# Kernel tuning notes

Measured on AMD Instinct MI355X. Metric: run time of the kernel, lower is better.

## Reference

```python
"""One inference step of a 2-layer hybrid decoder trunk (Diff-attention + Conformer-conv / S5) with sandwich RMSNorm, ALiBi and 16 Hymba-style meta tokens.

Layer 0 (even): one combined input projection -> [differential attention (8 heads, ALiBi) | Conformer conv module (GLU -> causal depthwise conv w=31 -> channel LayerNorm -> swish)] -> concat -> one output projection.
Layer 1 (odd): S5-style grouped complex-diagonal SSM (128 groups of 16 channels, 64 complex states each, ZOH, associative scan) -> Re(C h) + D u -> GELU + half-GLU -> output projection.
Every layer: x += post_norm(mixer(pre_norm(x))); x += post_norm(SwiGLU(pre_norm(x))).

Inputs: x_prompt (BATCH, SEQ, D_MODEL), x_sample (DEC_BATCH, DEC_SEQ, D_MODEL),
  cache_k (N_EVEN, N_POOL, PAGE_SIZE, N_DH, 2, DK), cache_v (N_EVEN, N_POOL, PAGE_SIZE, N_DH, DV),
  state_conv (N_EVEN, DEC_BATCH, CONV_W-1, D_CONV), state_ssm_re / state_ssm_im (N_ODD, DEC_BATCH, N_SSM_GROUPS, SSM_P),
  page_table (DEC_BATCH, N_PAGES) int32, then weights.
Returns (y_prompt (BATCH, SEQ, D), y_sample (DEC_BATCH, DEC_SEQ, D),
  k_prompt (N_EVEN, BATCH, SEQ+16, N_DH, 2, DK), v_prompt (N_EVEN, BATCH, SEQ+16, N_DH, DV),
  k_sample (N_EVEN, DEC_BATCH, DEC_SEQ, N_DH, 2, DK), v_sample (N_EVEN, DEC_BATCH, DEC_SEQ, N_DH, DV),
  conv_prompt (N_EVEN, BATCH, CONV_W-1, D_CONV), conv_sample (N_EVEN, DEC_BATCH, CONV_W-1, D_CONV),
  ssm_re_prompt, ssm_im_prompt (N_ODD, BATCH, G, P), ssm_re_sample, ssm_im_sample (N_ODD, DEC_BATCH, G, P)).
"""
import math
import jax, jax.numpy as jnp
from jax import lax

D_MODEL = 2048
BATCH = 4
SEQ = 2048
DEPTH = 2
DEC_BATCH = 8
DEC_SEQ = 4
PAST_LEN = 16384
PAGE_SIZE = 128

N_META = 16
N_EVEN = (DEPTH + 1) // 2
N_ODD = DEPTH // 2
D_ATT = D_MODEL // 2
N_DH = 8
DK = D_ATT // N_DH // 2
DV = 2 * DK
D_CONV = D_MODEL - D_ATT
CONV_W = 31
Q_BLOCK = 128
D_SSM = D_MODEL
SSM_GROUP = 16
N_SSM_GROUPS = D_SSM // SSM_GROUP
SSM_P = 64
D_FF = ((8 * D_MODEL // 3 + 255) // 256) * 256
EPS = 1e-6


def rms_norm(x, g):
    xf = x.astype(jnp.float32)
    y = xf * lax.rsqrt(jnp.mean(xf * xf, axis=-1, keepdims=True) + EPS)
    return (y * g.astype(jnp.float32)).astype(x.dtype)


def layer_norm(x, g, b):
    xf = x.astype(jnp.float32)
    mu = jnp.mean(xf, axis=-1, keepdims=True)
    var = jnp.mean(jnp.square(xf - mu), axis=-1, keepdims=True)
    y = (xf - mu) * lax.rsqrt(var + EPS)
    return (y * g.astype(jnp.float32) + b.astype(jnp.float32)).astype(x.dtype)


def alibi_slopes(n):
    return jnp.array([2.0 ** (-8.0 * (i + 1) / n) for i in range(n)], dtype=jnp.float32)


def diff_attn_core(q, qpos, segs, lam):
    slopes = alibi_slopes(N_DH)
    qf = q.astype(jnp.float32) * (DK ** -0.5)
    scores = []
    for k, v, kpos in segs:
        s = jnp.einsum('bqhmd,bshmd->bhmqs', qf, k.astype(jnp.float32))
        dist = (qpos[:, None] - kpos[None, :]).astype(jnp.float32)
        s = s - slopes[None, :, None, None, None] * jnp.abs(dist)
        scores.append(jnp.where(dist >= 0, s, -jnp.inf))
    p = jax.nn.softmax(jnp.concatenate(scores, axis=-1), axis=-1)
    out = 0.0
    off = 0
    for k, v, kpos in segs:
        n = kpos.shape[0]
        out = out + jnp.einsum('bhmqs,bshe->bqhme', p[..., off:off + n], v.astype(jnp.float32))
        off += n
    return out[:, :, :, 0] - lam * out[:, :, :, 1]


def prompt_diff_attention(q, k, v, lam):
    B, T = q.shape[0], q.shape[1]
    n_blk = -(-T // Q_BLOCK)
    t_pad = n_blk * Q_BLOCK
    qb = jnp.pad(q, ((0, 0), (0, t_pad - T), (0, 0), (0, 0), (0, 0)))
    qb = qb.reshape(B, n_blk, Q_BLOCK, N_DH, 2, DK).swapaxes(0, 1)
    kpos = jnp.arange(T, dtype=jnp.int32)

    def one(args):
        q_blk, start = args
        qpos = start + jnp.arange(Q_BLOCK, dtype=jnp.int32)
        return diff_attn_core(q_blk, qpos, [(k, v, kpos)], lam)

    o = lax.map(one, (qb, jnp.arange(n_blk, dtype=jnp.int32) * Q_BLOCK))
    return o.swapaxes(0, 1).reshape(B, t_pad, N_DH, DV)[:, :T]


def causal_dwconv(g_ext, w, b):
    out = lax.conv_general_dilated(g_ext, w.astype(g_ext.dtype)[:, None, :], window_strides=(1,),
                                   padding='VALID', dimension_numbers=('NWC', 'WIO', 'NWC'),
                                   feature_group_count=g_ext.shape[-1])
    return out + b.astype(g_ext.dtype)


def even_mixer(h, e, prm, past, conv_prev):
    B, T, _ = h.shape
    proj = h @ prm['w_in_even'][e]
    q, k, v, cv, cg = jnp.split(proj, [D_ATT, 2 * D_ATT, 3 * D_ATT, 3 * D_ATT + D_CONV], axis=-1)
    q = q.reshape(B, T, N_DH, 2, DK)
    k = k.reshape(B, T, N_DH, 2, DK)
    v = v.reshape(B, T, N_DH, DV)
    lam_init = 0.8 - 0.6 * math.exp(-0.3 * (2 * e))
    lq = prm['lambda_q'][e].astype(jnp.float32)
    lk = prm['lambda_k'][e].astype(jnp.float32)
    lam = jnp.exp(jnp.sum(lq[0] * lk[0])) - jnp.exp(jnp.sum(lq[1] * lk[1])) + lam_init
    if past is None:
        o = prompt_diff_attention(q, k, v, lam)
    else:
        cache_k, cache_v, page_table = past
        past_len = page_table.shape[1] * PAGE_SIZE
        k_past = cache_k[e, page_table].reshape(B, past_len, N_DH, 2, DK)
        v_past = cache_v[e, page_table].reshape(B, past_len, N_DH, DV)
        qpos = past_len + jnp.arange(T, dtype=jnp.int32)
        o = diff_attn_core(q, qpos, [(k_past, v_past, jnp.arange(past_len, dtype=jnp.int32)), (k, v, qpos)], lam)
    o = (rms_norm(o, prm['subln_g'][e]) * (1.0 - lam_init)).reshape(B, T, D_ATT).astype(h.dtype)
    g = cv * jax.nn.sigmoid(cg)
    if conv_prev is None:
        conv_prev = jnp.zeros((B, CONV_W - 1, D_CONV), g.dtype)
    g_ext = jnp.concatenate([conv_prev.astype(g.dtype), g], axis=1)
    c = causal_dwconv(g_ext, prm['conv_w'][e], prm['conv_b'][e])
    c = jax.nn.silu(layer_norm(c, prm['conv_ln_g'][e], prm['conv_ln_b'][e]))
    y = jnp.concatenate([o, c], axis=-1) @ prm['w_out_even'][e]
    return y, k, v, g_ext[:, -(CONV_W - 1):]


def odd_mixer(h, o, prm, h0_re, h0_im):
    B, T, _ = h.shape
    f32 = jnp.float32
    u = (h @ prm['w_in_odd'][o]).reshape(B, T, N_SSM_GROUPS, SSM_GROUP).astype(f32)
    lam_c = lax.complex(prm['ssm_a_re'][o].astype(f32), prm['ssm_a_im'][o].astype(f32))
    dt = jnp.exp(prm['ssm_log_dt'][o].astype(f32))[:, None]
    abar = jnp.exp(lam_c * dt)
    coef = (abar - 1.0) / lam_c
    b_re = prm['ssm_b_re'][o].astype(f32)
    b_im = prm['ssm_b_im'][o].astype(f32)
    bb_re = coef.real[..., None] * b_re - coef.imag[..., None] * b_im
    bb_im = coef.real[..., None] * b_im + coef.imag[..., None] * b_re
    bu = lax.complex(jnp.einsum('gpc,btgc->btgp', bb_re, u), jnp.einsum('gpc,btgc->btgp', bb_im, u))
    h0 = lax.complex(h0_re.astype(f32), h0_im.astype(f32))
    bu = bu.at[:, 0].add(abar * h0)
    a_seq = jnp.broadcast_to(abar, (1, T, N_SSM_GROUPS, SSM_P))

    def comb(l, r):
        a1, b1 = l
        a2, b2 = r
        return (a1 * a2, a2 * b1 + b2)

    _, states = lax.associative_scan(comb, (a_seq, bu), axis=1)
    y = (jnp.einsum('gcp,btgp->btgc', prm['ssm_c_re'][o].astype(f32), states.real)
         - jnp.einsum('gcp,btgp->btgc', prm['ssm_c_im'][o].astype(f32), states.imag)
         + prm['ssm_d'][o].astype(f32) * u)
    y = jax.nn.gelu(y.reshape(B, T, D_SSM)).astype(h.dtype)
    y = y * jax.nn.sigmoid(y @ prm['w_glu'][o])
    last = states[:, -1]
    return y @ prm['w_out_odd'][o], last.real, last.imag


def swiglu(h, wg, wu, wd):
    return (jax.nn.silu(h @ wg) * (h @ wu)) @ wd


def run_trunk(x, prm, past, conv_prev, ssm_prev_re, ssm_prev_im):
    B = x.shape[0]
    ks, vs, convs, sres, sims = [], [], [], [], []
    for l in range(DEPTH):
        h = rms_norm(x, prm['norm_mix_pre'][l])
        if l % 2 == 0:
            e = l // 2
            cp = None if conv_prev is None else conv_prev[e]
            m, k, v, c = even_mixer(h, e, prm, past, cp)
            ks.append(k)
            vs.append(v)
            convs.append(c)
        else:
            o = l // 2
            if ssm_prev_re is None:
                h0r = jnp.zeros((B, N_SSM_GROUPS, SSM_P), jnp.float32)
                h0i = h0r
            else:
                h0r, h0i = ssm_prev_re[o], ssm_prev_im[o]
            m, sr, si = odd_mixer(h, o, prm, h0r, h0i)
            sres.append(sr.astype(x.dtype))
            sims.append(si.astype(x.dtype))
        x = x + rms_norm(m, prm['norm_mix_post'][l])
        h = rms_norm(x, prm['norm_ffn_pre'][l])
        f = swiglu(h, prm['w_ffn_gate'][l], prm['w_ffn_up'][l], prm['w_ffn_down'][l])
        x = x + rms_norm(f, prm['norm_ffn_post'][l])
    return x, jnp.stack(ks), jnp.stack(vs), jnp.stack(convs), jnp.stack(sres), jnp.stack(sims)


def setup_inputs(seed: int = 0) -> dict:
    key = jax.random.key(seed)
    keys = iter(jax.random.split(key, 48))
    f32 = jnp.float32

    def nrm(shape, scale):
        return jax.random.normal(next(keys), shape, f32) * scale

    n_pages = PAST_LEN // PAGE_SIZE
    n_used = DEC_BATCH * n_pages
    n_pool = (5 * n_used + 3) // 4
    G, P = N_SSM_GROUPS, SSM_P
    inp = {}
    inp['x_prompt'] = nrm((BATCH, SEQ, D_MODEL), 1.0)
    inp['x_sample'] = nrm((DEC_BATCH, DEC_SEQ, D_MODEL), 1.0)
    inp['cache_k'] = nrm((N_EVEN, n_pool, PAGE_SIZE, N_DH, 2, DK), 1.0)
    inp['cache_v'] = nrm((N_EVEN, n_pool, PAGE_SIZE, N_DH, DV), 1.0)
    inp['state_conv'] = nrm((N_EVEN, DEC_BATCH, CONV_W - 1, D_CONV), 0.5)
    inp['state_ssm_re'] = nrm((N_ODD, DEC_BATCH, G, P), 0.1)
    inp['state_ssm_im'] = nrm((N_ODD, DEC_BATCH, G, P), 0.1)
    perm = jax.random.permutation(next(keys), n_pool)[:n_used]
    inp['page_table'] = perm.reshape(DEC_BATCH, n_pages).astype(jnp.int32)
    inp['meta_tokens'] = nrm((N_META, D_MODEL), 1.0)
    inp['norm_mix_pre'] = 1.0 + nrm((DEPTH, D_MODEL), 0.02)
    inp['norm_mix_post'] = 1.0 + nrm((DEPTH, D_MODEL), 0.02)
    inp['norm_ffn_pre'] = 1.0 + nrm((DEPTH, D_MODEL), 0.02)
    inp['norm_ffn_post'] = 1.0 + nrm((DEPTH, D_MODEL), 0.02)
    inp['w_in_even'] = nrm((N_EVEN, D_MODEL, 3 * D_ATT + 2 * D_CONV), D_MODEL ** -0.5)
    inp['lambda_q'] = nrm((N_EVEN, 2, DK), 0.1)
    inp['lambda_k'] = nrm((N_EVEN, 2, DK), 0.1)
    inp['subln_g'] = 1.0 + nrm((N_EVEN, DV), 0.02)
    inp['conv_w'] = nrm((N_EVEN, CONV_W, D_CONV), CONV_W ** -0.5)
    inp['conv_b'] = nrm((N_EVEN, D_CONV), 0.01)
    inp['conv_ln_g'] = 1.0 + nrm((N_EVEN, D_CONV), 0.02)
    inp['conv_ln_b'] = nrm((N_EVEN, D_CONV), 0.01)
    inp['w_out_even'] = nrm((N_EVEN, D_ATT + D_CONV, D_MODEL), (D_ATT + D_CONV) ** -0.5)
    inp['w_in_odd'] = nrm((N_ODD, D_MODEL, D_SSM), D_MODEL ** -0.5)
    inp['ssm_a_re'] = -0.5 * jnp.exp(nrm((N_ODD, G, P), 0.1))
    inp['ssm_a_im'] = math.pi * jnp.arange(P, dtype=f32)[None, None, :] + nrm((N_ODD, G, P), 0.01)
    inp['ssm_b_re'] = nrm((N_ODD, G, P, SSM_GROUP), (2.0 * SSM_GROUP) ** -0.5)
    inp['ssm_b_im'] = nrm((N_ODD, G, P, SSM_GROUP), (2.0 * SSM_GROUP) ** -0.5)
    inp['ssm_c_re'] = nrm((N_ODD, G, SSM_GROUP, P), (2.0 * P) ** -0.5)
    inp['ssm_c_im'] = nrm((N_ODD, G, SSM_GROUP, P), (2.0 * P) ** -0.5)
    inp['ssm_d'] = nrm((N_ODD, G, SSM_GROUP), 1.0)
    inp['ssm_log_dt'] = jax.random.uniform(next(keys), (N_ODD, G), f32, math.log(1e-3), math.log(1e-1))
    inp['w_glu'] = nrm((N_ODD, D_SSM, D_SSM), D_SSM ** -0.5)
    inp['w_out_odd'] = nrm((N_ODD, D_SSM, D_MODEL), D_SSM ** -0.5)
    inp['w_ffn_gate'] = nrm((DEPTH, D_MODEL, D_FF), D_MODEL ** -0.5)
    inp['w_ffn_up'] = nrm((DEPTH, D_MODEL, D_FF), D_MODEL ** -0.5)
    inp['w_ffn_down'] = nrm((DEPTH, D_FF, D_MODEL), D_FF ** -0.5)
    return inp


def reference(x_prompt, x_sample, cache_k, cache_v, state_conv, state_ssm_re, state_ssm_im, page_table,
              meta_tokens, norm_mix_pre, norm_mix_post, norm_ffn_pre, norm_ffn_post,
              w_in_even, lambda_q, lambda_k, subln_g, conv_w, conv_b, conv_ln_g, conv_ln_b, w_out_even,
              w_in_odd, ssm_a_re, ssm_a_im, ssm_b_re, ssm_b_im, ssm_c_re, ssm_c_im, ssm_d, ssm_log_dt,
              w_glu, w_out_odd, w_ffn_gate, w_ffn_up, w_ffn_down):
    prm = dict(norm_mix_pre=norm_mix_pre, norm_mix_post=norm_mix_post, norm_ffn_pre=norm_ffn_pre,
               norm_ffn_post=norm_ffn_post, w_in_even=w_in_even, lambda_q=lambda_q, lambda_k=lambda_k,
               subln_g=subln_g, conv_w=conv_w, conv_b=conv_b, conv_ln_g=conv_ln_g, conv_ln_b=conv_ln_b,
               w_out_even=w_out_even, w_in_odd=w_in_odd, ssm_a_re=ssm_a_re, ssm_a_im=ssm_a_im,
               ssm_b_re=ssm_b_re, ssm_b_im=ssm_b_im, ssm_c_re=ssm_c_re, ssm_c_im=ssm_c_im, ssm_d=ssm_d,
               ssm_log_dt=ssm_log_dt, w_glu=w_glu, w_out_odd=w_out_odd, w_ffn_gate=w_ffn_gate,
               w_ffn_up=w_ffn_up, w_ffn_down=w_ffn_down)
    B = x_prompt.shape[0]
    meta = jnp.broadcast_to(meta_tokens.astype(x_prompt.dtype)[None], (B, N_META, x_prompt.shape[-1]))
    xp = jnp.concatenate([meta, x_prompt], axis=1)
    yp, k_prompt, v_prompt, conv_prompt, ssm_re_prompt, ssm_im_prompt = run_trunk(xp, prm, None, None, None, None)
    y_prompt = yp[:, N_META:]
    y_sample, k_sample, v_sample, conv_sample, ssm_re_sample, ssm_im_sample = run_trunk(
        x_sample, prm, (cache_k, cache_v, page_table), state_conv, state_ssm_re, state_ssm_im)
    return (y_prompt, y_sample, k_prompt, v_prompt, k_sample, v_sample, conv_prompt, conv_sample,
            ssm_re_prompt, ssm_im_prompt, ssm_re_sample, ssm_im_sample)
```

## Files before the change

kernel.hip:

```cpp
#ifndef HOST_EMU
#include <hip/hip_runtime.h>
#include <cstdio>
#include <cstdint>
#include <cmath>
#define LAS __attribute__((address_space(3)))
#define GAS __attribute__((address_space(1)))
typedef short bf16x8 __attribute__((ext_vector_type(8)));
typedef float f32x4 __attribute__((ext_vector_type(4)));
typedef float f32x2 __attribute__((ext_vector_type(2)));
typedef float f32x16 __attribute__((ext_vector_type(16)));
typedef unsigned u32x4 __attribute__((ext_vector_type(4)));
typedef unsigned u32x2 __attribute__((ext_vector_type(2)));
__device__ __forceinline__ float px_shfl_xor(float v, int m) { return __shfl_xor(v, m); }
__device__ __forceinline__ float px_shfl(float v, int src) { return __shfl(v, src); }
__device__ __forceinline__ int px_shfl_i(int v, int src) { return __shfl(v, src); }
__device__ __forceinline__ int px_readlane(int v, int src) { return __builtin_amdgcn_readlane(v, src); }
__device__ __forceinline__ int px_rfl(int v) { return __builtin_amdgcn_readfirstlane(v); }
__device__ __forceinline__ void px_wave_sync() { asm volatile("s_waitcnt lgkmcnt(0)" ::: "memory"); __builtin_amdgcn_wave_barrier(); }
__device__ __forceinline__ void px_block_sync() { __syncthreads(); }
__device__ __forceinline__ float px_exp2(float x) { return __builtin_amdgcn_exp2f(x); }
__device__ __forceinline__ float px_rcp(float x) { return __builtin_amdgcn_rcpf(x); }
__device__ __forceinline__ float px_rsq(float x) { return 1.0f / sqrtf(x); }
__device__ __forceinline__ void px_swap32(float a, float b, float& r0, float& r1) {
    auto rr = __builtin_amdgcn_permlane32_swap(__float_as_uint(a), __float_as_uint(b), false, false); r0 = __uint_as_float(rr[0]); r1 = __uint_as_float(rr[1]); }
__device__ __forceinline__ void px_swap16(float a, float b, float& r0, float& r1) {
    auto rr = __builtin_amdgcn_permlane16_swap(__float_as_uint(a), __float_as_uint(b), false, false); r0 = __uint_as_float(rr[0]); r1 = __uint_as_float(rr[1]); }
template <int CTRL> __device__ __forceinline__ float px_dpp(float x) { return __builtin_bit_cast(float, __builtin_amdgcn_mov_dpp(__builtin_bit_cast(int, x), CTRL, 0xf, 0xf, true)); }
__device__ __forceinline__ f32x4 px_mfma16(bf16x8 a, bf16x8 b, f32x4 c) { return __builtin_amdgcn_mfma_f32_16x16x32_bf16(a, b, c, 0, 0, 0); }
__device__ __forceinline__ f32x16 px_mfma32(bf16x8 a, bf16x8 b, f32x16 c) { return __builtin_amdgcn_mfma_f32_32x32x16_bf16(a, b, c, 0, 0, 0); }
typedef __bf16 px_bf16x2 __attribute__((ext_vector_type(2)));
__device__ __forceinline__ float px_dot2(unsigned k, unsigned q, float acc) { return __builtin_amdgcn_fdot2_f32_bf16(__builtin_bit_cast(px_bf16x2, k), __builtin_bit_cast(px_bf16x2, q), acc, false); }
template <class T> __device__ __forceinline__ T px_ntload(const T* p) { return __builtin_nontemporal_load(p); }
__device__ __forceinline__ u32x4 px_bufload16(const void* ubase, unsigned voff) {
    const __amdgpu_buffer_rsrc_t rs = __builtin_amdgcn_make_buffer_rsrc((void*)ubase, (short)0, 0x20000000, 0x00020000);
    return __builtin_amdgcn_raw_buffer_load_b128(rs, voff, 0, 2); }
#define PX_DYN_LDS(name) extern __shared__ __attribute__((aligned(16))) unsigned char name[]
__device__ __forceinline__ unsigned px_atomic_add(unsigned* p, unsigned v) { return __hip_atomic_fetch_add(p, v, __ATOMIC_RELAXED, __HIP_MEMORY_SCOPE_AGENT); }
__device__ __forceinline__ unsigned px_cvtpk(float lo, float hi) { f32x2 v = {lo, hi}; px_bf16x2 b = __builtin_convertvector(v, px_bf16x2); return __builtin_bit_cast(unsigned, b); }
#define EMU_UNIT_OK(u) true
#define PX_OPAQUE_S(x) asm volatile("" : "+s"(x))
#define PX_OPAQUE_V(x) asm volatile("" : "+v"(x))
__device__ __forceinline__ int px_lane_id() { int l; asm volatile("v_mbcnt_lo_u32_b32 %0, -1, 0\n\tv_mbcnt_hi_u32_b32 %0, -1, %0" : "=v"(l)); return l; }
#else
#define PX_OPAQUE_S(x) asm volatile("" : "+r"(x))
#define PX_OPAQUE_V(x) asm volatile("" : "+r"(x))
static inline u32x4 px_bufload16(const void* ubase, unsigned voff) { return *(const u32x4*)((const char*)ubase + voff); }
static inline int px_lane_id() { return g_cur->tid & 63; }
static inline unsigned px_cvtpk(float lo, float hi);
#define EMU_UNIT_OK(u) ((u) >= emu_unit_lo && (u) < emu_unit_hi)
#endif

typedef unsigned short bf16;
__device__ __forceinline__ unsigned f2bf(float f) { unsigned u = __builtin_bit_cast(unsigned, f); return (u + 0x7fffu + ((u >> 16) & 1u)) >> 16; }
__device__ __forceinline__ unsigned pk2(float lo, float hi) { return f2bf(lo) | (f2bf(hi) << 16); }
#ifdef HOST_EMU
static inline unsigned px_cvtpk(float lo, float hi) { return pk2(lo, hi); }
#endif
__device__ __forceinline__ float bf_lo(unsigned w) { return __builtin_bit_cast(float, w << 16); }
__device__ __forceinline__ float bf_hi(unsigned w) { return __builtin_bit_cast(float, w & 0xffff0000u); }
__device__ __forceinline__ float bf2f(bf16 b) { return __builtin_bit_cast(float, (unsigned)b << 16); }
__device__ __forceinline__ float sigmoidf_(float x) { return px_rcp(1.0f + px_exp2(-1.4426950408889634f * x)); }
__device__ __forceinline__ float siluf_(float x) { return x * sigmoidf_(x); }
__device__ __forceinline__ float gelu_tanh(float x) {
    const float u = 1.5957691216057308f * (x + 0.044715f * x * x * x); return x * sigmoidf_(u); }
__device__ __forceinline__ float wave_sum(float v) {
#pragma unroll
    for (int o = 1; o < 64; o <<= 1) v += px_shfl_xor(v, o);
    return v; }
__device__ __forceinline__ float wave_max(float v) {
#pragma unroll
    for (int o = 1; o < 64; o <<= 1) v = fmaxf(v, px_shfl_xor(v, o));
    return v; }

constexpr int DM = 2048, NBATCH = 4, SEQ = 2048, TFULL = 2064, MAIN = 8192, META0 = 8192, NMETA = 16, SMP0 = 8208, NSMP = 32, NREAL = 8240, MP = 8448;
constexpr int DFF = 5632, NGU = 2 * DFF, NIN0 = 5120, TPREF = 128, KROWS = TPREF + SEQ;
constexpr int NPAGE = 128, PAGE_TOK = 128, PASTLEN = 16384;
constexpr float EPSN = 1e-6f;
constexpr float QSCALE = 0.125f * 1.4426950408889634f;
constexpr size_t OFF_YP = 0, OFF_YS = OFF_YP + (size_t)NBATCH * SEQ * DM, OFF_KP = OFF_YS + (size_t)NSMP * DM, OFF_VP = OFF_KP + (size_t)NBATCH * TFULL * 1024,
                 OFF_KS = OFF_VP + (size_t)NBATCH * TFULL * 1024, OFF_VS = OFF_KS + (size_t)NSMP * 1024, OFF_CP = OFF_VS + (size_t)NSMP * 1024, OFF_CS = OFF_CP + (size_t)NBATCH * 30 * 1024,
                 OFF_SRP = OFF_CS + (size_t)8 * 30 * 1024, OFF_SIP = OFF_SRP + (size_t)NBATCH * 128 * 64, OFF_SRS = OFF_SIP + (size_t)NBATCH * 128 * 64, OFF_SIS = OFF_SRS + (size_t)8 * 128 * 64,
                 OUT_TOTAL = OFF_SIS + (size_t)8 * 128 * 64;
enum { I_XP = 0, I_XS, I_CK, I_CV, I_SCONV, I_SSRE, I_SSIM, I_PT, I_META, I_NMPRE, I_NMPOST, I_NFPRE, I_NFPOST, I_WIN0, I_LQ, I_LK, I_SUBG, I_CW, I_CB, I_CLG, I_CLB, I_WOUT0,
       I_WIN1, I_ARE, I_AIM, I_BRE, I_BIM, I_CRE, I_CIM, I_SD, I_LDT, I_WGLU, I_WOUT1, I_WG, I_WU, I_WD, N_IN };
constexpr size_t MiB = 1u << 20;
constexpr size_t WS_CTL = 0, CTL_ZERO_BYTES = 1 * MiB;
constexpr size_t WS_PAR = 1 * MiB;
constexpr size_t PAR_LAM = 0, PAR_ABAR = 4096, PAR_PW = 131072, PAR_BBT = 1 * MiB, PAR_CCT = 2 * MiB;
constexpr size_t WS_WIN0 = 16 * MiB, WS_WOUT0 = 36 * MiB, WS_WGU0 = 44 * MiB, WS_WD0 = 88 * MiB, WS_WIN1 = 110 * MiB, WS_WGLU = 118 * MiB, WS_WOUT1 = 126 * MiB, WS_WGU1 = 134 * MiB, WS_WD1 = 178 * MiB;
constexpr size_t WS_XB = 200 * MiB, WS_RS = 234 * MiB, WS_XX = 235 * MiB, WS_Q = 238 * MiB, WS_KB = 256 * MiB, WS_VB = 274 * MiB, WS_G = 292 * MiB, WS_O2 = 310 * MiB, WS_OC = 342 * MiB;
constexpr size_t WS_M = 376 * MiB, WS_HID = 442 * MiB, WS_U = 534 * MiB, WS_Y = 568 * MiB, WS_Y2 = 602 * MiB, WS_SSME = 636 * MiB, WS_DEC = 640 * MiB, WS_END = 672 * MiB;
constexpr int NSD = 4;
constexpr int DEC_REC = 132;
constexpr int CW_TMO = 0, CW_CODE = 1, CW_BAR = 4096;

namespace pg8 {
#ifndef HOST_EMU
#define PG8_LAS __attribute__((address_space(3)))
#else
#define PG8_LAS
#endif
typedef unsigned short bf16_t;
typedef short bf16x8 __attribute__((ext_vector_type(8)));
typedef float f32x4 __attribute__((ext_vector_type(4)));
typedef unsigned u32x4 __attribute__((ext_vector_type(4)));
constexpr int BM = 256, BK = 64, HALF = 128, HTB = HALF * BK * 2  , STAGE_BYTES = 8 * HTB, NXCD = 8, WGM = 8;

__host__ __device__ __forceinline__ int lds_byte(int r, int c) { const int st = (r >> 4) * 2 + (c >> 5), rr = r & 15, cc = c & 31, ob = rr * 64 + cc * 2; return st * 1024 + (ob ^ (((ob >> 9) & 1) << 5)); }
__host__ __device__ __forceinline__ void stage_rc(int b, int& R, int& C) { const int st = b / 1024, sb = b % 1024, swz = sb ^ (((sb >> 9) & 1) << 5); R = (st >> 1) * 16 + swz / 64; C = (st & 1) * 32 + (swz % 64) / 2; }
__host__ __device__ __forceinline__ int perm32(int rho) { const int n = rho >> 4, i = rho & 15; return 8 * (i >> 2) + 4 * n + (i & 3); }

struct Unit { int pm, pn; };
struct Gemm { const bf16_t* A; const bf16_t* Bt; int M, N, K; };

struct StaticOrder {
    int nM, nN, nwg, G, c;
    __host__ __device__ void init(int M, int N, int G_, int c_) { nM = M / BM; nN = N / BM; nwg = nM * nN; G = G_; c = c_; }
    __host__ __device__ bool next(int i, Unit& u) const {
        const long L = (long)i * G + c; if (L >= nwg) return false;
        int wgid = (int)L; { const int q = nwg / NXCD, r = nwg % NXCD, xcd = wgid % NXCD, off = wgid / NXCD; wgid = (xcd < r ? xcd * (q + 1) : r * (q + 1) + (xcd - r) * q) + off; }
        const int nig = WGM * nN, gid = wgid / nig, fm = gid * WGM, gsz = (nM - fm) < WGM ? (nM - fm) : WGM;
        u.pm = fm + ((wgid % nig) % gsz); u.pn = (wgid % nig) / gsz; return true;
    }
    __device__ __forceinline__ void a_ready(const Unit&) const {}
    __device__ __forceinline__ void done(const Unit&) const {}
};

}
namespace pg8 {
#ifndef HOST_EMU
__device__ __forceinline__ unsigned cvtpk(float lo, float hi) { unsigned r; asm volatile("v_cvt_pk_bf16_f32 %0, %1, %2" : "=v"(r) : "v"(lo), "v"(hi)); return r; }
#else
inline unsigned cvtpk(float lo, float hi) { return pk2(lo, hi); }
#endif
__device__ __forceinline__ u32x4 pack8(f32x4 a, f32x4 b) { u32x4 w; w.x = cvtpk(a[0], a[1]); w.y = cvtpk(a[2], a[3]); w.z = cvtpk(b[0], b[1]); w.w = cvtpk(b[2], b[3]); return w; }
__device__ __forceinline__ f32x4 sig4(f32x4 x) { f32x4 r; r[0] = sigmoidf_(x[0]); r[1] = sigmoidf_(x[1]); r[2] = sigmoidf_(x[2]); r[3] = sigmoidf_(x[3]); return r; }

struct EpiIn0 {
    static constexpr bool PERM = true, AFTER_DRAIN = false;
    const float* rs; bf16* Qb; bf16* Kb; bf16* Vb; bf16* Gb; float* out;
    __device__ __forceinline__ void operator()(const f32x4 (&acc)[2][2][4][2], const Unit& u, int wr, int wc, int fr, int fq) const {
        const int pn = u.pn, cl = wc * 32 + 8 * fq;
#pragma unroll
        for (int ai = 0; ai < 2; ++ai)
#pragma unroll
            for (int m = 0; m < 4; ++m) {
                const int row = u.pm * BM + ai * HALF + wr * 64 + m * 16 + fr;
                if (row >= NREAL) continue;
                const float r = rs[row];
                if (pn < 12) {
#pragma unroll
                    for (int bj = 0; bj < 2; ++bj) {
                        f32x4 v0 = acc[ai][bj][m][0] * r, v1 = acc[ai][bj][m][1] * r;
                        const int col = 256 * (pn & 3) + 128 * bj + cl;
                        if (pn < 4) { v0 = v0 * QSCALE; v1 = v1 * QSCALE; *(u32x4*)(Qb + (size_t)row * 1024 + col) = pack8(v0, v1); }
                        else {
                            bf16* B = pn < 8 ? Kb : Vb; const u32x4 w = pack8(v0, v1);
                            if (row < MAIN) { const int b = row >> 11, s = row & 2047;
                                *(u32x4*)(B + ((size_t)(b * KROWS + TPREF + s) * 1024 + col)) = w;
                                float* o = out + (pn < 8 ? OFF_KP : OFF_VP) + ((size_t)(b * TFULL + NMETA + s) * 1024 + col); *(f32x4*)o = v0; *(f32x4*)(o + 4) = v1; }
                            else if (row < SMP0) { const int j = row - META0;
#pragma unroll
                                for (int bb = 0; bb < NBATCH; ++bb) { *(u32x4*)(B + ((size_t)(bb * KROWS + j) * 1024 + col)) = w;
                                    float* o = out + (pn < 8 ? OFF_KP : OFF_VP) + ((size_t)(bb * TFULL + j) * 1024 + col); *(f32x4*)o = v0; *(f32x4*)(o + 4) = v1; } }
                            else { const int i = row - SMP0; float* o = out + (pn < 8 ? OFF_KS : OFF_VS) + ((size_t)i * 1024 + col); *(f32x4*)o = v0; *(f32x4*)(o + 4) = v1; }
                        }
                    }
                } else {
                    const int ch = 128 * (pn - 12) + cl;
                    const f32x4 g0 = (acc[ai][0][m][0] * r) * sig4(acc[ai][1][m][0] * r), g1 = (acc[ai][0][m][1] * r) * sig4(acc[ai][1][m][1] * r);
                    *(u32x4*)(Gb + (size_t)row * 1024 + ch) = pack8(g0, g1);
                    if (row < MAIN) { const int s = row & 2047; if (s >= SEQ - 30) { const int b = row >> 11; float* o = out + OFF_CP + ((size_t)(b * 30 + (s - (SEQ - 30))) * 1024 + ch); *(f32x4*)o = g0; *(f32x4*)(o + 4) = g1; } }
                    else if (row >= SMP0) { const int i = row - SMP0; float* o = out + OFF_CS + ((size_t)((i >> 2) * 30 + 26 + (i & 3)) * 1024 + ch); *(f32x4*)o = g0; *(f32x4*)(o + 4) = g1; }
                }
            }
    }
};
struct EpiF32 {
    static constexpr bool PERM = false, AFTER_DRAIN = false;
    float* M; int ldc;
    __device__ __forceinline__ void operator()(const f32x4 (&acc)[2][2][4][2], const Unit& u, int wr, int wc, int fr, int fq) const {
        const int col0 = u.pn * BM + wc * 32 + 4 * fq;
#pragma unroll
        for (int ai = 0; ai < 2; ++ai)
#pragma unroll
            for (int m = 0; m < 4; ++m) { const int row = u.pm * BM + ai * HALF + wr * 64 + m * 16 + fr; if (row >= NREAL) continue;
                float* rp = M + (size_t)row * ldc + col0;
#pragma unroll
                for (int bj = 0; bj < 2; ++bj)
#pragma unroll
                    for (int n = 0; n < 2; ++n) *(f32x4*)(rp + bj * HALF + n * 16) = acc[ai][bj][m][n]; }
    }
};
struct EpiGU {
    static constexpr bool PERM = true, AFTER_DRAIN = false;
    const float* rs; bf16* H;
    __device__ __forceinline__ void operator()(const f32x4 (&acc)[2][2][4][2], const Unit& u, int wr, int wc, int fr, int fq) const {
        const int hc = 128 * u.pn + wc * 32 + 8 * fq;
#pragma unroll
        for (int ai = 0; ai < 2; ++ai)
#pragma unroll
            for (int m = 0; m < 4; ++m) { const int row = u.pm * BM + ai * HALF + wr * 64 + m * 16 + fr; const float r = rs[row];
                f32x4 h[2];
#pragma unroll
                for (int n = 0; n < 2; ++n) { const f32x4 g = acc[ai][0][m][n] * r, up = acc[ai][1][m][n] * r; h[n] = g * sig4(g) * up; }
                *(u32x4*)(H + (size_t)row * DFF + hc) = pack8(h[0], h[1]); }
    }
};
struct EpiU {
    static constexpr bool PERM = true, AFTER_DRAIN = false;
    const float* rs; bf16* U;
    __device__ __forceinline__ void operator()(const f32x4 (&acc)[2][2][4][2], const Unit& u, int wr, int wc, int fr, int fq) const {
#pragma unroll
        for (int ai = 0; ai < 2; ++ai)
#pragma unroll
            for (int m = 0; m < 4; ++m) { const int row = u.pm * BM + ai * HALF + wr * 64 + m * 16 + fr; const float r = rs[row];
#pragma unroll
                for (int bj = 0; bj < 2; ++bj) *(u32x4*)(U + (size_t)row * DM + u.pn * BM + bj * HALF + wc * 32 + 8 * fq) = pack8(acc[ai][bj][m][0] * r, acc[ai][bj][m][1] * r); }
    }
};
struct EpiGlu {
    static constexpr bool PERM = true, AFTER_DRAIN = false;
    const bf16* Y; bf16* Y2;
    __device__ __forceinline__ void operator()(const f32x4 (&acc)[2][2][4][2], const Unit& u, int wr, int wc, int fr, int fq) const {
#pragma unroll
        for (int ai = 0; ai < 2; ++ai)
#pragma unroll
            for (int m = 0; m < 4; ++m) { const int row = u.pm * BM + ai * HALF + wr * 64 + m * 16 + fr;
#pragma unroll
                for (int bj = 0; bj < 2; ++bj) { const size_t off = (size_t)row * DM + u.pn * BM + bj * HALF + wc * 32 + 8 * fq;
                    const u32x4 yv = *(const u32x4*)(Y + off);
                    const f32x4 y0 = {bf_lo(yv.x), bf_hi(yv.x), bf_lo(yv.y), bf_hi(yv.y)}, y1 = {bf_lo(yv.z), bf_hi(yv.z), bf_lo(yv.w), bf_hi(yv.w)};
                    *(u32x4*)(Y2 + off) = pack8(y0 * sig4(acc[ai][bj][m][0]), y1 * sig4(acc[ai][bj][m][1])); } }
    }
};
#ifdef HOST_EMU
template <class Epi, class Sched, bool ALIGN_EPI = false, bool SP2 = false>
inline void gemm_phase(unsigned char* lds, const Gemm g, const Sched& S, const Epi& E) {
    const int tid = threadIdx.x, wid = tid >> 6, lane = tid & 63, wr = wid >> 2, wc = wid & 3, fr = lane & 15, fq = lane >> 4;
    Unit cur;
    for (int ui = 0; S.next(ui, cur); ++ui) {
        const long L = (long)ui * S.G + S.c; if (!EMU_UNIT_OK(L)) continue;
        f32x4 acc[2][2][4][2];
        for (int ai = 0; ai < 2; ++ai) for (int bj = 0; bj < 2; ++bj) for (int m = 0; m < 4; ++m) for (int n = 0; n < 2; ++n) for (int i = 0; i < 4; ++i) {
            const int row = cur.pm * BM + ai * HALF + wr * 64 + m * 16 + fr;
            const int col = cur.pn * BM + bj * HALF + wc * 32 + (Epi::PERM ? 8 * fq + 4 * n + i : 16 * n + 4 * fq + i);
            const bf16_t* a = g.A + (size_t)row * g.K; const bf16_t* b = g.Bt + (size_t)col * g.K; double s = 0.0;
            for (int k = 0; k < g.K; ++k) s += (double)bf2f(a[k]) * (double)bf2f(b[k]);
            acc[ai][bj][m][n][i] = (float)s; }
        E(acc, cur, wr, wc, fr, fq);
    }
}
#endif
}
#ifndef HOST_EMU
namespace pg8 {
template <class Epi, class Sched, bool ALIGN_EPI = false, bool SP2 = false>
__device__ __forceinline__ void gemm_phase(PG8_LAS unsigned char* lds, const Gemm g, const Sched& S, const Epi& E) {
    const int tid = threadIdx.x, wid = __builtin_amdgcn_readfirstlane(tid >> 6), lane = tid & 63, wr = wid >> 2, wc = wid & 3, fr = lane & 15, fq = lane >> 4;
    const int K = g.K, nt = K / BK;
    unsigned voffA[2], voffB[2];
#pragma unroll
    for (int i = 0; i < 2; ++i) { int R, C; stage_rc(tid * 16 + i * 8192, R, C); const int Rb = Epi::PERM ? ((R & ~31) + perm32(R & 31)) : R;
        voffA[i] = (unsigned)(R * K + C) * 2u; voffB[i] = (unsigned)(Rb * K + C) * 2u; }
    const size_t kstep = (size_t)(BK * 2);
    const size_t hstep = (size_t)HALF * K * 2;
    const size_t tstep = 2 * hstep;
    const unsigned ldsw = (unsigned)wid * 1024u;
    const int aoff = lds_byte(wr * 64 + fr, fq * 8), boff = lds_byte(wc * 32 + fr, fq * 8);
#define PG8_SA(b, h) (((b) * 2 + (h)) * HTB)
#define PG8_SB(b, h) ((4 + (b) * 2 + (h)) * HTB)
#define PG8_STAGE(bufoff, gbase, voff) do { _Pragma("unroll") for (int _i = 0; _i < 2; ++_i) \
        __builtin_amdgcn_global_load_lds((const unsigned*)((const char*)(gbase) + (voff)[_i]), (PG8_LAS unsigned*)(lds + (bufoff) + ldsw + _i * 8192), 16, 0, 0); } while (0)
#define PG8_LDA(dst, b, h) do { _Pragma("unroll") for (int m = 0; m < 4; ++m) _Pragma("unroll") for (int k = 0; k < 2; ++k) dst[m][k] = *(const PG8_LAS bf16x8*)(lds + PG8_SA(b, h) + aoff + m * 2048 + k * 1024); } while (0)
#define PG8_LDB(dst, b, h) do { _Pragma("unroll") for (int n = 0; n < 2; ++n) _Pragma("unroll") for (int k = 0; k < 2; ++k) dst[n][k] = *(const PG8_LAS bf16x8*)(lds + PG8_SB(b, h) + boff + n * 2048 + k * 1024); } while (0)
#define PG8_MMA(ai, bj, At, Bt) do { __builtin_amdgcn_s_setprio(1); _Pragma("unroll") for (int m = 0; m < 4; ++m) _Pragma("unroll") for (int n = 0; n < 2; ++n) _Pragma("unroll") for (int k = 0; k < 2; ++k) \
        acc[ai][bj][m][n] = __builtin_amdgcn_mfma_f32_16x16x32_bf16(Bt[n][k], At[m][k], acc[ai][bj][m][n], 0, 0, 0); __builtin_amdgcn_s_setprio(0); } while (0)
#define PG8_WAIT_V(n) asm volatile("s_waitcnt vmcnt(" #n ")" ::: "memory")
#define PG8_WAIT_L(n) asm volatile("s_waitcnt lgkmcnt(" #n ")" ::: "memory")
#define PG8_BAR __builtin_amdgcn_s_barrier()
#define PG8_SCHED __builtin_amdgcn_sched_barrier(0)
    Unit cur, nxt; int ui = 0;
    if (!S.next(0, cur)) return;
    f32x4 acc[2][2][4][2];
#pragma unroll
    for (int a = 0; a < 2; ++a)
#pragma unroll
        for (int b = 0; b < 2; ++b)
#pragma unroll
            for (int m = 0; m < 4; ++m)
#pragma unroll
                for (int n = 0; n < 2; ++n) acc[a][b][m][n] = (f32x4){0.f, 0.f, 0.f, 0.f};
    bf16x8 At[4][2], B0[2][2], B1[2][2];
    const char* cA = (const char*)g.A + (size_t)cur.pm * tstep; const char* cB = (const char*)g.Bt + (size_t)cur.pn * tstep;
    S.a_ready(cur);
    if constexpr (SP2) {
        PG8_STAGE(PG8_SB(0, 0), cB, voffB); PG8_STAGE(PG8_SB(0, 1), cB + hstep, voffB); PG8_STAGE(PG8_SA(0, 0), cA, voffA); PG8_STAGE(PG8_SA(0, 1), cA + hstep, voffA);
        if (wr == 1) PG8_BAR;
        PG8_WAIT_V(2); PG8_BAR;
        PG8_STAGE(PG8_SB(1, 0), cB + kstep, voffB); PG8_STAGE(PG8_SA(1, 0), cA + kstep, voffA); PG8_STAGE(PG8_SB(1, 1), cB + hstep + kstep, voffB);
        PG8_WAIT_V(6); PG8_BAR;
    } else {
        PG8_STAGE(PG8_SB(0, 0), cB, voffB); PG8_STAGE(PG8_SA(0, 0), cA, voffA); PG8_STAGE(PG8_SB(0, 1), cB + hstep, voffB); PG8_STAGE(PG8_SA(0, 1), cA + hstep, voffA);
        if (wr == 1) PG8_BAR;
        PG8_WAIT_V(4); PG8_BAR;
        PG8_STAGE(PG8_SB(1, 0), cB + kstep, voffB); PG8_STAGE(PG8_SA(1, 0), cA + kstep, voffA); PG8_STAGE(PG8_SB(1, 1), cB + hstep + kstep, voffB);
        PG8_WAIT_V(6); PG8_BAR;
    }
    for (;;) {
        const bool has_next = S.next(ui + 1, nxt);
        const char* nA = has_next ? (const char*)g.A + (size_t)nxt.pm * tstep : cA; const char* nB = has_next ? (const char*)g.Bt + (size_t)nxt.pn * tstep : cB;
        for (int t = 0; t < nt; t += 2) {
            const bool last = (t == nt - 2);
            const char* a1 = cA + (size_t)(t + 1) * kstep;
            const char* a2 = last ? nA : cA + (size_t)(t + 2) * kstep; const char* b2 = last ? nB : cB + (size_t)(t + 2) * kstep;
            const char* a3 = a2 + kstep; const char* b3 = b2 + kstep;
            if (last && has_next) S.a_ready(nxt);
            if constexpr (SP2) {
            PG8_LDB(B0, 0, 0); PG8_LDB(B1, 0, 1); PG8_SCHED; PG8_LDA(At, 0, 0); PG8_STAGE(PG8_SA(1, 1), a1 + hstep, voffA);
            PG8_WAIT_V(8); PG8_WAIT_L(0); PG8_BAR; PG8_MMA(0, 0, At, B0); PG8_MMA(0, 1, At, B1); PG8_BAR; PG8_SCHED;
            PG8_LDA(At, 0, 1); PG8_STAGE(PG8_SB(0, 0), b2, voffB); PG8_STAGE(PG8_SB(0, 1), b2 + hstep, voffB); PG8_STAGE(PG8_SA(0, 0), a2, voffA);
            PG8_WAIT_V(8); PG8_WAIT_L(0); PG8_BAR; PG8_MMA(1, 0, At, B0); PG8_MMA(1, 1, At, B1); PG8_BAR; PG8_SCHED;
            PG8_LDB(B0, 1, 0); PG8_LDB(B1, 1, 1); PG8_SCHED; PG8_LDA(At, 1, 0); PG8_STAGE(PG8_SA(0, 1), a2 + hstep, voffA);
            PG8_WAIT_V(8); PG8_WAIT_L(0); PG8_BAR; PG8_MMA(0, 0, At, B0); PG8_MMA(0, 1, At, B1); PG8_BAR; PG8_SCHED;
            PG8_LDA(At, 1, 1); PG8_STAGE(PG8_SB(1, 0), b3, voffB); PG8_STAGE(PG8_SB(1, 1), b3 + hstep, voffB); PG8_STAGE(PG8_SA(1, 0), a3, voffA);
            PG8_WAIT_V(8); PG8_WAIT_L(0); PG8_BAR; PG8_MMA(1, 0, At, B0); PG8_MMA(1, 1, At, B1); PG8_BAR; PG8_SCHED;
            } else {
            PG8_LDB(B0, 0, 0); PG8_SCHED; PG8_LDA(At, 0, 0); PG8_STAGE(PG8_SA(1, 1), a1 + hstep, voffA);
            PG8_WAIT_L(8); PG8_BAR; PG8_WAIT_L(0); PG8_MMA(0, 0, At, B0); PG8_BAR; PG8_SCHED;
            PG8_LDB(B1, 0, 1); PG8_STAGE(PG8_SB(0, 0), b2, voffB);
            PG8_BAR; PG8_WAIT_L(0); PG8_MMA(0, 1, At, B1); PG8_BAR;
            PG8_LDA(At, 0, 1); PG8_STAGE(PG8_SA(0, 0), a2, voffA);
            PG8_BAR; PG8_WAIT_L(0); PG8_MMA(1, 0, At, B0); PG8_BAR; PG8_SCHED;
            PG8_STAGE(PG8_SB(0, 1), b2 + hstep, voffB);
            PG8_WAIT_V(6); PG8_BAR; PG8_MMA(1, 1, At, B1); PG8_BAR;
            PG8_LDB(B0, 1, 0); PG8_SCHED; PG8_LDA(At, 1, 0); PG8_STAGE(PG8_SA(0, 1), a2 + hstep, voffA);
            PG8_WAIT_L(8); PG8_BAR; PG8_WAIT_L(0); PG8_MMA(0, 0, At, B0); PG8_BAR; PG8_SCHED;
            PG8_LDB(B1, 1, 1); PG8_STAGE(PG8_SB(1, 0), b3, voffB);
            PG8_BAR; PG8_WAIT_L(0); PG8_MMA(0, 1, At, B1); PG8_BAR;
            PG8_LDA(At, 1, 1); PG8_STAGE(PG8_SA(1, 0), a3, voffA);
            PG8_BAR; PG8_WAIT_L(0); PG8_MMA(1, 0, At, B0); PG8_BAR; PG8_SCHED;
            PG8_STAGE(PG8_SB(1, 1), b3 + hstep, voffB);
            PG8_WAIT_V(6); PG8_BAR; PG8_MMA(1, 1, At, B1); PG8_BAR;
            }
        }
        if constexpr (ALIGN_EPI) { if (wr == 0) PG8_BAR; }
        if constexpr (!Epi::AFTER_DRAIN) { E(acc, cur, wr, wc, fr, fq); S.done(cur); }
        if (!has_next) break;
#pragma unroll
        for (int a = 0; a < 2; ++a)
#pragma unroll
            for (int b = 0; b < 2; ++b)
#pragma unroll
                for (int m = 0; m < 4; ++m)
#pragma unroll
                    for (int n = 0; n < 2; ++n) acc[a][b][m][n] = (f32x4){0.f, 0.f, 0.f, 0.f};
        cur = nxt; cA = nA; cB = nB; ++ui;
        if constexpr (ALIGN_EPI) { if (wr == 1) PG8_BAR; }
    }
    PG8_WAIT_V(0);
    if constexpr (!ALIGN_EPI) { if (wr == 0) PG8_BAR; }
    PG8_BAR;
    if constexpr (Epi::AFTER_DRAIN) { E.fused(acc, cur, wr, wc, fr, fq, lds, wid, lane); S.done(cur); }
#undef PG8_SA
#undef PG8_SB
#undef PG8_STAGE
#undef PG8_LDA
#undef PG8_LDB
#undef PG8_MMA
#undef PG8_WAIT_V
#undef PG8_WAIT_L
#undef PG8_BAR
#undef PG8_SCHED
}
}

#include <hip/hip_bf16.h>
namespace attn_body {
using bf16=__hip_bfloat16;
using bf16x8=__attribute__((ext_vector_type(8)))short;
using s16x4=__attribute__((ext_vector_type(4)))short;
using f32x16=__attribute__((ext_vector_type(16)))float;
using u32x4=__attribute__((ext_vector_type(4)))unsigned;
constexpr int D=64,PQ=1024,PO=2048;
constexpr int NW=8,QBLK=32,QB=QBLK*NW,KVBLK=64,KPRE=128;
__device__ __forceinline__ int crow(int r,int hi){return (r&3)+8*(r>>2)+4*hi;}
#define SBAR() __builtin_amdgcn_sched_barrier(0)
__device__ __forceinline__ void cmask(f32x16&p0,f32x16&p1,int jb,int qrel,int hi){
  const float NEG=-INFINITY; int hv=hi; asm volatile("":"+v"(hv)); int kb=64*jb+4*hv;
  #pragma unroll
  for(int r=0;r<16;++r){int kv=kb+(r&3)+8*(r>>2); if(kv>qrel)p0[r]=NEG; if(kv+32>qrel)p1[r]=NEG;}
}

constexpr int NSLOT=3, SLOTB=8192;
constexpr int LDS_K=0, LDS_V=NSLOT*SLOTB, LDS_WS=2*NSLOT*SLOTB, LDS_OST=LDS_WS+NW*64*4, LDS_BYTES=LDS_OST+NW*4096;
constexpr float C2=0.125f*1.4426950408889634f;
__device__ __forceinline__ void glds16(const void*gsrc,unsigned lds_dst){unsigned keep;
  asm volatile("s_mov_b32 %0, m0\n\ts_mov_b32 m0, %2\n\ts_nop 0\n\tglobal_load_lds_dwordx4 %1, off\n\ts_mov_b32 m0, %0":"=&s"(keep):"v"(gsrc),"s"(lds_dst):"memory");}
__device__ __forceinline__ float max3f(float a,float b,float c){float r;asm("v_max3_f32 %0, %1, %2, %3":"=v"(r):"v"(a),"v"(b),"v"(c));return r;}
__device__ __forceinline__ float max2f(float a,float b){float r;asm("v_max_f32_e32 %0, %1, %2":"=v"(r):"v"(a),"v"(b));return r;}
__device__ __forceinline__ float fadd_s(float a,float b){float r;asm("v_add_f32_e32 %0, %1, %2":"=v"(r):"v"(a),"v"(b));return r;}
__device__ __forceinline__ float fsub_s(float a,float b){float r;asm("v_sub_f32_e32 %0, %1, %2":"=v"(r):"v"(a),"v"(b));return r;}
typedef float f32x2_t __attribute__((ext_vector_type(2))); typedef __bf16 bf16x2_t __attribute__((ext_vector_type(2)));
__device__ __forceinline__ unsigned cvtpk_s(float lo,float hi){f32x2_t v={lo,hi};bf16x2_t b=__builtin_convertvector(v,bf16x2_t);return __builtin_bit_cast(unsigned,b);}
#define WAIT_BAR(N) asm volatile("s_waitcnt vmcnt(" #N ") lgkmcnt(0)\n\ts_barrier":::"memory")

__device__ __forceinline__ void qkt(f32x16&p0,f32x16&p1,const char*Kslot,const bf16x8*qr,const f32x16&negm,int r32,int hi){
  const char*kb=Kslot+hi*1024+r32*16;
  #pragma unroll
  for(int d0=0;d0<4;++d0){
    const bf16x8 b0=*reinterpret_cast<const bf16x8*>(kb+d0*2048);
    const bf16x8 b1=*reinterpret_cast<const bf16x8*>(kb+d0*2048+512);
    if(d0==0){p0=__builtin_amdgcn_mfma_f32_32x32x16_bf16(b0,qr[0],negm,0,0,0);p1=__builtin_amdgcn_mfma_f32_32x32x16_bf16(b1,qr[0],negm,0,0,0);}
    else{p0=__builtin_amdgcn_mfma_f32_32x32x16_bf16(b0,qr[d0],p0,0,0,0);p1=__builtin_amdgcn_mfma_f32_32x32x16_bf16(b1,qr[d0],p1,0,0,0);}}
}
typedef __attribute__((address_space(3))) const char* lds_cptr;
typedef short v4i16_t __attribute__((ext_vector_type(4)));
__device__ __forceinline__ void kload8(bf16x8*kf,lds_cptr kp){
  kf[0]=*(const __attribute__((address_space(3))) bf16x8*)(kp);      kf[1]=*(const __attribute__((address_space(3))) bf16x8*)(kp+512);
  kf[2]=*(const __attribute__((address_space(3))) bf16x8*)(kp+2048); kf[3]=*(const __attribute__((address_space(3))) bf16x8*)(kp+2560);
  kf[4]=*(const __attribute__((address_space(3))) bf16x8*)(kp+4096); kf[5]=*(const __attribute__((address_space(3))) bf16x8*)(kp+4608);
  kf[6]=*(const __attribute__((address_space(3))) bf16x8*)(kp+6144); kf[7]=*(const __attribute__((address_space(3))) bf16x8*)(kp+6656);
}
__device__ __forceinline__ void kload2(bf16x8*kf,lds_cptr kp,int j){ kf[2*j]=*(const __attribute__((address_space(3))) bf16x8*)(kp+j*2048); kf[2*j+1]=*(const __attribute__((address_space(3))) bf16x8*)(kp+j*2048+512); }
__device__ __forceinline__ s16x4 vtr(lds_cptr p){ return __builtin_bit_cast(s16x4,__builtin_amdgcn_ds_read_tr16_b64_v4i16((__attribute__((address_space(3))) v4i16_t*)p)); }
__device__ __forceinline__ float rowmax(const f32x16&p0,const f32x16&p1){
  float a=max3f(p0[0],p0[1],p1[0]),b=max3f(p0[2],p0[3],p1[1]);a=max3f(a,p1[2],p1[3]);
  #pragma unroll
  for(int r=4;r<16;r+=4){a=max3f(a,p0[r],p0[r+1]);b=max3f(b,p0[r+2],p0[r+3]);a=max3f(a,p1[r],p1[r+1]);b=max3f(b,p1[r+2],p1[r+3]);}
  const float m=max2f(a,b);
  auto rr=__builtin_amdgcn_permlane32_swap(__float_as_uint(m),__float_as_uint(m),false,false);
  return max2f(__uint_as_float(rr[0]),__uint_as_float(rr[1]));
}
__device__ __forceinline__ void pv(f32x16*o,int vb,bf16x8 pa0,bf16x8 pa1,bf16x8 pa2,bf16x8 pa3){
  #pragma unroll
  for(int d0=0;d0<2;++d0){s16x4 lo[4],hi[4];
    #pragma unroll
    for(int ks=0;ks<4;++ks){
      asm volatile("ds_read_b64_tr_b16 %0,%1 offset:%c2":"=&v"(lo[ks]):"v"(vb),"i"(d0*4096+ks*1024):"memory");
      asm volatile("ds_read_b64_tr_b16 %0,%1 offset:%c2":"=&v"(hi[ks]):"v"(vb),"i"(d0*4096+ks*1024+512):"memory");}
    asm volatile("s_waitcnt lgkmcnt(0)":::"memory");SBAR();
    #define PK(k) (bf16x8){lo[k][0],lo[k][1],lo[k][2],lo[k][3],hi[k][0],hi[k][1],hi[k][2],hi[k][3]}
    o[d0]=__builtin_amdgcn_mfma_f32_32x32x16_bf16(pa0,PK(0),o[d0],0,0,0);
    o[d0]=__builtin_amdgcn_mfma_f32_32x32x16_bf16(pa1,PK(1),o[d0],0,0,0);
    o[d0]=__builtin_amdgcn_mfma_f32_32x32x16_bf16(pa2,PK(2),o[d0],0,0,0);
    o[d0]=__builtin_amdgcn_mfma_f32_32x32x16_bf16(pa3,PK(3),o[d0],0,0,0);
    #undef PK
  }
}

#ifndef ATTN_STORE16
#define ATTN_STORE16(p,v) (*(u32x4*)(p)=(v))
#endif
template<int THRL> __device__ __forceinline__ void attn_unit(int qrow0,int krow0,int qb,int qcol,int vcol,int ocol,float sl2,const bf16*Q,const bf16*__restrict__ K,const bf16*__restrict__ V,bf16*O,char*shm){
  const int tid=threadIdx.x; int lane_=tid&63; asm volatile("":"+v"(lane_));
  const int lane=lane_,r32=lane&31,hi=lane>>5; const int wid=__builtin_amdgcn_readfirstlane(tid>>6);
  const int q0=qb*QB; constexpr int DM=PQ;
  const bf16*Qw=Q+(long)(qrow0+wid*QBLK)*DM+qcol;
  const bf16*Kh=K+(long)krow0*DM+qcol,*Vh=V+(long)krow0*DM+vcol;
  const float pos_last=(float)(16+q0+255), lanepart=sl2*(float)(4*hi);
  const unsigned lds0=(unsigned)(uintptr_t)shm;
  float*wsf=(float*)(shm+LDS_WS)+wid*64;
  const bf16*ksrc=Kh+(long)lane*DM+wid*8;
  const bf16*vsrc=Vh+(long)(16*(wid&3)+(lane>>2))*DM+(wid>>2)*32+(lane&3)*8;
  const unsigned kdst=lds0+LDS_K+wid*1024, vdst=lds0+LDS_V+wid*1024;
  #define DMA_K(t,slot) glds16(ksrc+(long)(t)*KVBLK*DM,(unsigned)__builtin_amdgcn_readfirstlane(kdst+(slot)))
  #define DMA_V(t,slot) glds16(vsrc+(long)(t)*KVBLK*DM,(unsigned)__builtin_amdgcn_readfirstlane(vdst+(slot)))
  const int vb0=(int)(lds0+LDS_V)+((lane>>4)&1)*32+(lane&3)*8+(4*hi+((lane&15)>>2))*64;
  const char*Kbase=shm+LDS_K; bf16x8 kf[8];
  const lds_cptr shm3=(lds_cptr)shm; const lds_cptr kp0=shm3+LDS_K+hi*1024+r32*16; const lds_cptr vp0=shm3+LDS_V+((lane>>4)&1)*32+(lane&3)*8+(4*hi+((lane&15)>>2))*64;
  const int NT=(KPRE+q0+QB)/KVBLK;
  DMA_K(0,0);DMA_V(0,0);DMA_K(1,SLOTB);
  bf16x8 qr[4];
  #pragma unroll
  for(int d0=0;d0<4;++d0)qr[d0]=*reinterpret_cast<const bf16x8*>(&Qw[(long)r32*DM+d0*16+hi*8]);
  float mhat=0.f,l_reg=0.f;f32x16 o[2];o[0]=f32x16{};o[1]=f32x16{};const f32x16 negm=f32x16{};
  const int qrel=wid*QBLK+r32;
  #define CMASK(P0,P1,t) do{int jb_=(t)-(NT-4); if(jb_>=0)cmask(P0,P1,jb_,qrel,hi);}while(0)
  #define ABIAS(P0,P1,t) do{ const float tb_=((t)==1)?-INFINITY:sl2*((float)(64*(t)-112)-pos_last); const float b0_=tb_+lanepart-mhat, b1_=b0_+32.f*sl2; \
    _Pragma("unroll") for(int r=0;r<16;++r){ const float cr_=(float)((r&3)+8*(r>>2)); P0[r]=fmaf(sl2,cr_,P0[r]+b0_); P1[r]=fmaf(sl2,cr_,P1[r]+b1_);} }while(0)
  #define ABIAS0(P0,P1) do{ const float b0_=lanepart-sl2*pos_last; \
    _Pragma("unroll") for(int r=0;r<16;++r){ const float cr_=(float)((r&3)+8*(r>>2)); P0[r]=(r<8)?fmaf(sl2,cr_,P0[r]+b0_):-INFINITY; P1[r]=-INFINITY;} }while(0)
  bool resc=false;
  #define START(P0,P1) do{ const float rm=rowmax(P0,P1); resc=false; \
    { const float dl=rm; mhat=fadd_s(mhat,dl); \
      _Pragma("unroll") for(int r=0;r<16;++r){P0[r]=fsub_s(P0[r],dl);P1[r]=fsub_s(P1[r],dl);} \
      } \
    _Pragma("unroll") for(int r=0;r<16;++r)P0[r]=__builtin_amdgcn_exp2f(P0[r]); }while(0)
  #define RESC() do{ if(resc){ asm volatile("s_waitcnt lgkmcnt(0)":::"memory"); \
      _Pragma("unroll") for(int d_=0;d_<2;++d_) _Pragma("unroll") for(int r=0;r<16;++r)o[d_][r]*=wsf[crow(r,hi)]; } }while(0)
  f32x16 pA0,pA1,pB0,pB1;
  int sl_prev=0,sl_cur=0,sl_next=SLOTB;
  #define ROT() do{sl_prev=sl_cur;sl_cur=sl_next;sl_next=(sl_next==(NSLOT-1)*SLOTB)?0:sl_next+SLOTB;}while(0)
  DMA_K(2,2*SLOTB);
  WAIT_BAR(3);
  qkt(pA0,pA1,Kbase,qr,negm,r32,hi);asm volatile("s_nop 15\n\ts_nop 7":"+v"(pA0),"+v"(pA1));ABIAS0(pA0,pA1);
  START(pA0,pA1);
  _Pragma("unroll") for(int r=0;r<16;++r)pA1[r]=__builtin_amdgcn_exp2f(pA1[r]);
  WAIT_BAR(0);
  DMA_K(3,0);DMA_V(1,SLOTB);
  ROT();
  kload8(kf,kp0+sl_cur);
  WAIT_BAR(2);
  s16x4 vlo[8],vhi[8]; u32x4 pw0,pw1,pw2,pw3;
  #define PKW(P,B) cvtpk_s(P[B],P[B+1])
  #define PAF(k) __builtin_bit_cast(bf16x8,pw##k)
  #define VFR(i) (bf16x8){vlo[i][0],vlo[i][1],vlo[i][2],vlo[i][3],vhi[i][0],vhi[i][1],vhi[i][2],vhi[i][3]}
  #define PIN(x) asm volatile("":"+v"(x))
  #define MX3(a,b,c) __builtin_fmaxf(__builtin_fmaxf((a),(b)),(c))
  #define GAPA(MF,A0,A1,A2,A3,W0,W1,PW) do{ MF; sacc+=A0; sacc+=A1; sacc+=A2; sacc+=A3; PIN(sacc); W0; W1; PIN(PW); SBAR(); }while(0)
  #define EX(v) __builtin_amdgcn_exp2f(v)
  #define GAPB(MF,X,B) do{ MF; X[B]=EX(X[B]); X[B+1]=EX(X[B+1]); X[B+2]=EX(X[B+2]); X[B+3]=EX(X[B+3]); PIN(X); SBAR(); }while(0)
  #define VRD(i) do{ vlo[i]=vtr(vp_+(((i)>>2)*4096+((i)&3)*1024)); vhi[i]=vtr(vp_+(((i)>>2)*4096+((i)&3)*1024+512)); }while(0)
  #define KRD(G,j) do{ if(G){ kload2(kf,kp0+sl_next,j); SBAR(); } }while(0)
  #define STEP(C0,C1,P0,P1,t,GK,GV,GL) do{ SBAR(); \
    const lds_cptr vp_=vp0+sl_prev; \
    VRD(0); SBAR(); float sacc=(P0[0]+P0[1]); \
    GAPA(C0=__builtin_amdgcn_mfma_f32_32x32x16_bf16(kf[0],qr[0],negm,0,0,0), P0[2],P0[3],P0[4],P0[5],     pw0[0]=PKW(P0,0), pw0[1]=PKW(P0,2), pw0); \
    VRD(4); SBAR(); GAPA(C1=__builtin_amdgcn_mfma_f32_32x32x16_bf16(kf[1],qr[0],negm,0,0,0), P0[6],P0[7],P0[8],P0[9],     pw0[2]=PKW(P0,4), pw0[3]=PKW(P0,6), pw0); \
    VRD(1); SBAR(); GAPA(C0=__builtin_amdgcn_mfma_f32_32x32x16_bf16(kf[2],qr[1],C0,0,0,0),   P0[10],P0[11],P0[12],P0[13], pw1[0]=PKW(P0,8), pw1[1]=PKW(P0,10), pw1); \
    VRD(5); SBAR(); GAPA(C1=__builtin_amdgcn_mfma_f32_32x32x16_bf16(kf[3],qr[1],C1,0,0,0),   P0[14],P0[15],P1[0],P1[1],   pw1[2]=PKW(P0,12),pw1[3]=PKW(P0,14), pw1); \
    VRD(2); SBAR(); GAPA(C0=__builtin_amdgcn_mfma_f32_32x32x16_bf16(kf[4],qr[2],C0,0,0,0),   P1[2],P1[3],P1[4],P1[5],     pw2[0]=PKW(P1,0), pw2[1]=PKW(P1,2), pw2); \
    VRD(6); SBAR(); GAPA(C1=__builtin_amdgcn_mfma_f32_32x32x16_bf16(kf[5],qr[2],C1,0,0,0),   P1[6],P1[7],P1[8],P1[9],     pw2[2]=PKW(P1,4), pw2[3]=PKW(P1,6), pw2); \
    VRD(3); SBAR(); GAPA(C0=__builtin_amdgcn_mfma_f32_32x32x16_bf16(kf[6],qr[3],C0,0,0,0),   P1[10],P1[11],P1[12],P1[13], pw3[0]=PKW(P1,8), pw3[1]=PKW(P1,10), pw3); \
    VRD(7); SBAR(); GAPA(C1=__builtin_amdgcn_mfma_f32_32x32x16_bf16(kf[7],qr[3],C1,0,0,0),   P1[14],P1[15],0.f,0.f,       pw3[2]=PKW(P1,12),pw3[3]=PKW(P1,14), pw3); \
    l_reg+=sacc; \
    if(GK){DMA_K((t)+3,sl_cur);} if(GV){DMA_V((t)+1,sl_next);} \
    ABIAS(C0,C1,t); CMASK(C0,C1,t); \
    { float a=MX3(C0[0],C0[1],C1[0]),b=MX3(C0[2],C0[3],C1[1]); a=MX3(a,C1[2],C1[3]); \
      _Pragma("unroll") for(int r=4;r<16;r+=4){a=MX3(a,C0[r],C0[r+1]);b=MX3(b,C0[r+2],C0[r+3]);a=MX3(a,C1[r],C1[r+1]);b=MX3(b,C1[r+2],C1[r+3]);} \
      float rm=__builtin_fmaxf(a,b); { auto rr=__builtin_amdgcn_permlane32_swap(__float_as_uint(rm),__float_as_uint(rm),false,false); rm=__builtin_fmaxf(__uint_as_float(rr[0]),__uint_as_float(rr[1])); } \
      resc=false; \
      if(__builtin_expect(__any(rm>(float)THRL),0)){ const float dl=__builtin_fmaxf(rm,0.f); mhat+=dl; \
        _Pragma("unroll") for(int r=0;r<16;++r){C0[r]-=dl;C1[r]-=dl;} \
        const float f=__builtin_amdgcn_exp2f(-dl); l_reg*=f; if(hi==0)wsf[r32]=f; resc=true; } } \
    SBAR(); \
    GAPB(o[0]=__builtin_amdgcn_mfma_f32_32x32x16_bf16(PAF(0),VFR(0),o[0],0,0,0), C0,0); \
    GAPB(o[1]=__builtin_amdgcn_mfma_f32_32x32x16_bf16(PAF(0),VFR(4),o[1],0,0,0), C0,4); \
    KRD(GL,0); GAPB(o[0]=__builtin_amdgcn_mfma_f32_32x32x16_bf16(PAF(1),VFR(1),o[0],0,0,0), C0,8); \
    KRD(GL,1); GAPB(o[1]=__builtin_amdgcn_mfma_f32_32x32x16_bf16(PAF(1),VFR(5),o[1],0,0,0), C0,12); \
    KRD(GL,2); GAPB(o[0]=__builtin_amdgcn_mfma_f32_32x32x16_bf16(PAF(2),VFR(2),o[0],0,0,0), C1,0); \
    KRD(GL,3); GAPB(o[1]=__builtin_amdgcn_mfma_f32_32x32x16_bf16(PAF(2),VFR(6),o[1],0,0,0), C1,4); \
    GAPB(o[0]=__builtin_amdgcn_mfma_f32_32x32x16_bf16(PAF(3),VFR(3),o[0],0,0,0), C1,8); \
    GAPB(o[1]=__builtin_amdgcn_mfma_f32_32x32x16_bf16(PAF(3),VFR(7),o[1],0,0,0), C1,12); \
    }while(0)
  int t=1;
  #undef CMASK
  #define CMASK(P0,P1,t) do{}while(0)
  for(;t+5<NT;t+=2){
    STEP(pB0,pB1,pA0,pA1,t,true,true,true);     WAIT_BAR(2); RESC(); ROT();
    STEP(pA0,pA1,pB0,pB1,t+1,true,true,true);   WAIT_BAR(2); RESC(); ROT();
  }
  #undef CMASK
  #define CMASK(P0,P1,t) do{int jb_=(t)-(NT-4); if(jb_>=0)cmask(P0,P1,jb_,qrel,hi);}while(0)
  #define ENDW(tt) do{ if((tt)+3<NT){WAIT_BAR(2);} else if((tt)+2<NT){WAIT_BAR(1);} else {WAIT_BAR(0);} }while(0)
  for(;t+1<NT;t+=2){
    STEP(pB0,pB1,pA0,pA1,t,(t+3<NT),(t+1<NT),(t+1<NT));       ENDW(t);   RESC(); ROT();
    STEP(pA0,pA1,pB0,pB1,t+1,(t+4<NT),(t+2<NT),(t+2<NT));     ENDW(t+1); RESC(); ROT();
  }
  STEP(pB0,pB1,pA0,pA1,NT-1,false,false,false); RESC();
  { float sacc=pB0[0]+pB0[1]; _Pragma("unroll") for(int r=2;r<16;++r)sacc+=pB0[r]; _Pragma("unroll") for(int r=0;r<16;++r)sacc+=pB1[r]; l_reg+=sacc;
    pw0=(u32x4){PKW(pB0,0),PKW(pB0,2),PKW(pB0,4),PKW(pB0,6)};pw1=(u32x4){PKW(pB0,8),PKW(pB0,10),PKW(pB0,12),PKW(pB0,14)};pw2=(u32x4){PKW(pB1,0),PKW(pB1,2),PKW(pB1,4),PKW(pB1,6)};pw3=(u32x4){PKW(pB1,8),PKW(pB1,10),PKW(pB1,12),PKW(pB1,14)};
    SBAR(); pv(o,vb0+sl_cur,PAF(0),PAF(1),PAF(2),PAF(3)); }
  #undef PKW
  #undef PAF
  #undef VFR
  #undef PIN
  #undef MX3
  #undef GAPA
  #undef GAPB
  #undef EX
  #undef VRD
  #undef KRD
  #undef STEP
  #undef ENDW
  { int lane_e=lane; asm volatile("":"+v"(lane_e)); const int lane=lane_e,r32=lane&31,hi=lane>>5;
  {auto rr=__builtin_amdgcn_permlane32_swap(__float_as_uint(l_reg),__float_as_uint(l_reg),false,false);l_reg=__uint_as_float(rr[0])+__uint_as_float(rr[1]);}
  if(hi==0)wsf[32+r32]=l_reg;asm volatile("s_waitcnt lgkmcnt(0)":::"memory");
  float rli[16];
  #pragma unroll
  for(int r=0;r<16;++r)rli[r]=__builtin_amdgcn_rcpf(wsf[32+crow(r,hi)]);
  bf16*Ow=O+(long)(qrow0+wid*QBLK)*PO+ocol;
  { bf16*stg=(bf16*)(shm+LDS_OST)+wid*2048;
    #pragma unroll
    for(int r=0;r<16;++r){const int orow=crow(r,hi);
      #pragma unroll
      for(int d0=0;d0<2;++d0)stg[orow*64+d0*32+r32]=__float2bfloat16(o[d0][r]*rli[r]);}
    asm volatile("s_waitcnt lgkmcnt(0)":::"memory");
    #pragma unroll
    for(int i=0;i<4;++i){const int row=i*8+(lane>>3),ch=lane&7; const u32x4 v=*(const u32x4*)(stg+row*64+ch*8); ATTN_STORE16(Ow+(long)row*PO+ch*8,v);} }
  }
  asm volatile("s_waitcnt lgkmcnt(0)\n\ts_barrier":::"memory");
  #undef DMA_K
  #undef DMA_V
  #undef CMASK
  #undef ABIAS
  #undef ABIAS0
  #undef START
  #undef RESC
  #undef ROT
}
constexpr int ATTN_LDS_BYTES=LDS_BYTES;
#undef SBAR
#undef WAIT_BAR
}

#define XB_TMO      128
#define XB_XCNT(j)  (256  + 64 * (j))
#define XB_XSUB(j)  (1280 + 64 * (j))
#define XB_XGEN(j)  (2304 + 64 * (j))
#define XB_TOP      3328
#define XB_TOPGEN   3392
#define XCD_BAR_WORDS 3456
#define XB_SPIN_CAP (1u << 18)

__device__ __forceinline__ unsigned xb_ld(unsigned* p)              { return __hip_atomic_load(p, __ATOMIC_RELAXED, __HIP_MEMORY_SCOPE_AGENT); }
__device__ __forceinline__ unsigned xb_add(unsigned* p, unsigned v) { return __hip_atomic_fetch_add(p, v, __ATOMIC_RELAXED, __HIP_MEMORY_SCOPE_AGENT); }
__device__ __forceinline__ unsigned xb_xcc_id() { return (unsigned)__builtin_amdgcn_s_getreg((3 << 11) | 20) & 0xFu; }
#define XB_SPIN(cond, bar) do { unsigned _sp = 0; while (cond) { __builtin_amdgcn_s_sleep(1); \
    if ((++_sp & 255u) == 0u) { if (xb_ld(&(bar)[XB_TMO])) break; if (_sp > XB_SPIN_CAP) { atomicAdd(&(bar)[XB_TMO], 1u); break; } } } } while (0)

struct XcdBarrier {
    unsigned* bar; unsigned x;
    volatile LAS unsigned* st;
};

__device__ __forceinline__ XcdBarrier xcd_barrier_post(unsigned* bar, volatile LAS unsigned* st) {
    XcdBarrier b; b.bar = bar; b.x = xb_xcc_id(); b.st = st;
    if (threadIdx.x == 0) (void)xb_add(&bar[XB_XCNT(b.x)], 1u);
    return b;
}
__device__ __forceinline__ void xcd_barrier_complete(unsigned* bar, unsigned x, unsigned& nloc, unsigned& nx) {
    const unsigned G = gridDim.x * gridDim.y * gridDim.z;
    unsigned sum, cnt, mine, sp = 0u;
    for (;;) {
        sum = 0u; cnt = 0u; mine = 0u;
#pragma unroll
        for (unsigned j = 0; j < 16; ++j) { const unsigned c = xb_ld(&bar[XB_XCNT(j)]); sum += c; cnt += (c > 0u) ? 1u : 0u; mine = (j == x) ? c : mine; }
        if (sum == G) break;
        __builtin_amdgcn_s_sleep(1);
        if ((++sp & 255u) == 0u) { if (xb_ld(&bar[XB_TMO])) break; if (sp > XB_SPIN_CAP) { atomicAdd(&bar[XB_TMO], 1u); break; } }
    }
    nloc = mine > 0u ? mine : 1u; nx = cnt > 0u ? cnt : 1u;
}

__device__ __forceinline__ void xcd_barrier(const XcdBarrier& b) {
    asm volatile("s_waitcnt vmcnt(0)" ::: "memory");
    __syncthreads();
    if (threadIdx.x == 0) {
        unsigned* bar = b.bar;
        __builtin_amdgcn_s_waitcnt(0);
        unsigned nloc = b.st[0], nx = b.st[1];
        if (nloc == 0u) { xcd_barrier_complete(bar, b.x, nloc, nx); b.st[0] = nloc; b.st[1] = nx; }
        const unsigned old = xb_add(&bar[XB_XSUB(b.x)], 1u);
        const unsigned gen = old / nloc;
        if (old + 1u == (gen + 1u) * nloc) {
            __builtin_amdgcn_fence(__ATOMIC_RELEASE, "agent");
            asm volatile("s_waitcnt vmcnt(0)" ::: "memory");
            const unsigned og = xb_add(&bar[XB_TOP], 1u);
            const unsigned tg = og / nx;
            if (og + 1u == (tg + 1u) * nx) xb_add(&bar[XB_TOPGEN], 1u);
            else XB_SPIN(xb_ld(&bar[XB_TOPGEN]) == tg, bar);
            __builtin_amdgcn_fence(__ATOMIC_ACQUIRE, "agent");
            xb_add(&bar[XB_XGEN(b.x)], 1u);
            asm volatile("s_waitcnt vmcnt(0)" ::: "memory");
        } else {
            XB_SPIN(xb_ld(&bar[XB_XGEN(b.x)]) == gen, bar);
            __builtin_amdgcn_fence(__ATOMIC_ACQUIRE, "agent");
            asm volatile("s_waitcnt vmcnt(0)" ::: "memory");
        }
    }
    __syncthreads();
}

#endif
constexpr int NWAVES = 8, NTHR = NWAVES * 64;
constexpr int RING_OFF = 0, RING_BYTES = 131072, LDSCTL_OFF = RING_BYTES, MISC_OFF = LDSCTL_OFF + 320, LDS_BYTES = 147456;
struct Frame {
    LAS unsigned char* lds;
    int tid, lane, wave, vcu, G;
    const void* const* in; float* out; unsigned char* ws;
    __device__ __forceinline__ const float* fin(int i) const { return (const float*)in[i]; }
};
struct Args { const void* in[N_IN]; float* out; unsigned char* ws; int ph_lo, ph_hi; };

__device__ __forceinline__ float* xrow_ptr(const Frame& F, int row) {
    if (row < MAIN) return F.out + OFF_YP + (size_t)row * DM;
    if (row < SMP0) return (float*)(F.ws + WS_XX) + (size_t)(row - META0) * DM;
    return F.out + OFF_YS + (size_t)(row - SMP0) * DM;
}
__device__ __forceinline__ const float* x0row_ptr(const Frame& F, int row) {
    if (row < MAIN) return F.fin(I_XP) + (size_t)row * DM;
    if (row < SMP0) return F.fin(I_META) + (size_t)(row - META0) * DM;
    return F.fin(I_XS) + (size_t)(row - SMP0) * DM;
}

__device__ __forceinline__ void wt_item(const float* W, int Nsrc, int srccol0, const float* scale, int k0, bf16* WT, int K, int dstrow0, LAS float* scr, int lane) {
#pragma unroll 8
    for (int i = 0; i < 32; ++i) { const int kk = 2 * i + (lane >> 5); float v = W[(size_t)(k0 + kk) * Nsrc + srccol0 + (lane & 31)]; if (scale) v *= scale[k0 + kk]; scr[kk * 33 + (lane & 31)] = v; }
    px_wave_sync();
    const int c = lane & 7;
#pragma unroll
    for (int j = 0; j < 4; ++j) { const int n = (lane >> 3) + 8 * j; const LAS float* s = scr + (8 * c) * 33 + n;
        u32x4 o; o.x = pk2(s[0 * 33], s[1 * 33]); o.y = pk2(s[2 * 33], s[3 * 33]); o.z = pk2(s[4 * 33], s[5 * 33]); o.w = pk2(s[6 * 33], s[7 * 33]);
        *(u32x4*)(WT + (size_t)(dstrow0 + n) * K + k0 + 8 * c) = o; }
    px_wave_sync();
}
constexpr int WI_IN0 = (DM / 64) * (NIN0 / 32), WI_SQ = (DM / 64) * (DM / 32), WI_GU = (DM / 64) * (NGU / 32), WI_D = (DFF / 64) * (DM / 32);
constexpr int WI_TOTAL = WI_IN0 + 4 * WI_SQ + 2 * WI_GU + 2 * WI_D;
__device__ __forceinline__ void p0_weight_item(const Frame& F, int it, LAS float* scr) {
    int r = it;
    if (r < WI_IN0) { const int nb = r % (NIN0 / 32), kb = r / (NIN0 / 32), n0 = nb * 32; int sc;
        if (n0 < 3072) sc = n0; else { const int j = (n0 - 3072) >> 8, o = (n0 - 3072) & 255; sc = (o < 128) ? 3072 + 128 * j + o : 4096 + 128 * j + (o - 128); }
        wt_item(F.fin(I_WIN0), NIN0, sc, F.fin(I_NMPRE), kb * 64, (bf16*)(F.ws + WS_WIN0), DM, n0, scr, F.lane); return; } r -= WI_IN0;
    if (r < WI_SQ) { wt_item(F.fin(I_WOUT0), DM, (r % 64) * 32, nullptr, (r / 64) * 64, (bf16*)(F.ws + WS_WOUT0), DM, (r % 64) * 32, scr, F.lane); return; } r -= WI_SQ;
    if (r < WI_SQ) { wt_item(F.fin(I_WIN1), DM, (r % 64) * 32, F.fin(I_NMPRE) + DM, (r / 64) * 64, (bf16*)(F.ws + WS_WIN1), DM, (r % 64) * 32, scr, F.lane); return; } r -= WI_SQ;
    if (r < WI_SQ) { wt_item(F.fin(I_WGLU), DM, (r % 64) * 32, nullptr, (r / 64) * 64, (bf16*)(F.ws + WS_WGLU), DM, (r % 64) * 32, scr, F.lane); return; } r -= WI_SQ;
    if (r < WI_SQ) { wt_item(F.fin(I_WOUT1), DM, (r % 64) * 32, nullptr, (r / 64) * 64, (bf16*)(F.ws + WS_WOUT1), DM, (r % 64) * 32, scr, F.lane); return; } r -= WI_SQ;
    if (r < 2 * WI_GU) { const int l = r / WI_GU; r -= l * WI_GU; const int nb = r % (NGU / 32), kb = r / (NGU / 32), n0 = nb * 32, j = n0 >> 8, o = n0 & 255;
        const float* W = (o < 128 ? F.fin(I_WG) : F.fin(I_WU)) + (size_t)l * DM * DFF;
        wt_item(W, DFF, 128 * j + (o & 127), F.fin(I_NFPRE) + l * DM, kb * 64, (bf16*)(F.ws + (l ? WS_WGU1 : WS_WGU0)), DM, n0, scr, F.lane); return; } r -= 2 * WI_GU;
    { const int l = r / WI_D; r -= l * WI_D; const int nb = r % 64, kb = r / 64;
        wt_item(F.fin(I_WD) + (size_t)l * DFF * DM, DM, nb * 32, nullptr, kb * 64, (bf16*)(F.ws + (l ? WS_WD1 : WS_WD0)), DFF, nb * 32, scr, F.lane); }
}
__device__ __forceinline__ void row_to_xb(const Frame& F, const float* xr, int row) {
    bf16* xb = (bf16*)(F.ws + WS_XB) + (size_t)row * DM; float* rs = (float*)(F.ws + WS_RS);
    f32x4 v[8]; float ss = 0.f;
#pragma unroll
    for (int j = 0; j < 8; ++j) { v[j] = *(const f32x4*)(xr + 4 * F.lane + 256 * j); ss += (v[j][0] * v[j][0] + v[j][1] * v[j][1]) + (v[j][2] * v[j][2] + v[j][3] * v[j][3]); }
    ss = wave_sum(ss);
#pragma unroll
    for (int j = 0; j < 8; ++j) { u32x2 w; w.x = pk2(v[j][0], v[j][1]); w.y = pk2(v[j][2], v[j][3]); *(u32x2*)(xb + 4 * F.lane + 256 * j) = w; }
    if (F.lane == 0) rs[row] = px_rsq(ss * (1.0f / DM) + EPSN);
}
__device__ __forceinline__ void p0_ssm_params(const Frame& F, int gp) {
    const int g = gp >> 6, p = gp & 63;
    const double are = F.fin(I_ARE)[gp], aim = F.fin(I_AIM)[gp], dt = exp((double)F.fin(I_LDT)[g]);
    const double mag = exp(are * dt); double sn, cs; sincos(aim * dt, &sn, &cs);
    const double abr = mag * cs, abi = mag * sn;
    const double nr = abr - 1.0, ni = abi, den = are * are + aim * aim;
    const double cr = (nr * are + ni * aim) / den, ci = (ni * are - nr * aim) / den;
    f32x2* AB = (f32x2*)(F.ws + WS_PAR + PAR_ABAR); AB[gp] = (f32x2){(float)abr, (float)abi};
    f32x2* PW = (f32x2*)(F.ws + WS_PAR + PAR_PW);
    for (int i = 0; i < 9; ++i) { const double k = 256.0 * i, mg = exp(are * dt * k); double s2, c2; sincos(aim * dt * k, &s2, &c2); PW[(g * 9 + i) * 64 + p] = (f32x2){(float)(mg * c2), (float)(mg * s2)}; }
    bf16* BBT = (bf16*)(F.ws + WS_PAR + PAR_BBT) + (size_t)g * 2048; bf16* CCT = (bf16*)(F.ws + WS_PAR + PAR_CCT) + (size_t)g * 2048;
    const int cb = (p >> 5) * 2, n = p & 31;
    for (int c = 0; c < 16; ++c) { const double br = F.fin(I_BRE)[gp * 16 + c], bi = F.fin(I_BIM)[gp * 16 + c];
        BBT[((cb + 0) * 32 + n) * 16 + c] = (bf16)f2bf((float)(cr * br - ci * bi)); BBT[((cb + 1) * 32 + n) * 16 + c] = (bf16)f2bf((float)(cr * bi + ci * br));
        CCT[c * 128 + 2 * p] = (bf16)f2bf(F.fin(I_CRE)[(g * 16 + c) * 64 + p]); CCT[c * 128 + 2 * p + 1] = (bf16)f2bf(-F.fin(I_CIM)[(g * 16 + c) * 64 + p]); }
}
__device__ __forceinline__ void p0_prologue(const Frame& F) {
    LAS float* scr = (LAS float*)(F.lds + RING_OFF + F.wave * 16384);
    const int gw = F.vcu * NWAVES + F.wave, NGW = F.G * NWAVES;
    for (int it = gw; it < WI_TOTAL; it += NGW) { if (!EMU_UNIT_OK(it)) continue; p0_weight_item(F, it, scr); }
    for (int row = gw; row < MP; row += NGW) { if (!EMU_UNIT_OK(WI_TOTAL + row)) continue;
        if (row < NREAL) row_to_xb(F, x0row_ptr(F, row), row);
        else { bf16* xb = (bf16*)(F.ws + WS_XB) + (size_t)row * DM; for (int j = 0; j < 4; ++j) *(u32x4*)(xb + 8 * F.lane + 512 * j) = (u32x4){0u, 0u, 0u, 0u}; if (F.lane == 0) ((float*)(F.ws + WS_RS))[row] = 0.f; } }
    for (int r = gw; r < NBATCH * (TPREF - NMETA); r += NGW) { if (!EMU_UNIT_OK(WI_TOTAL + MP + r)) continue;
        const int b = r / (TPREF - NMETA), j = NMETA + r % (TPREF - NMETA);
        bf16* kb = (bf16*)(F.ws + WS_KB) + (size_t)(b * KROWS + j) * 1024; bf16* vb = (bf16*)(F.ws + WS_VB) + (size_t)(b * KROWS + j) * 1024;
        for (int q = 0; q < 2; ++q) { *(u32x4*)(kb + 8 * F.lane + 512 * q) = (u32x4){0u, 0u, 0u, 0u}; *(u32x4*)(vb + 8 * F.lane + 512 * q) = (u32x4){0u, 0u, 0u, 0u}; } }
    const int gt = F.vcu * NTHR + F.tid, NGT = F.G * NTHR;
    for (int gp = gt; gp < 8192; gp += NGT) if (EMU_UNIT_OK(WI_TOTAL + MP + 1024 + gp)) p0_ssm_params(F, gp);
    if (gt == 0 && EMU_UNIT_OK(WI_TOTAL + MP + 1024 + 8192)) {
        const float* lq = F.fin(I_LQ); const float* lk = F.fin(I_LK); float s0 = 0.f, s1 = 0.f;
        for (int i = 0; i < 64; ++i) { s0 += lq[i] * lk[i]; s1 += lq[64 + i] * lk[64 + i]; }
        ((float*)(F.ws + WS_PAR + PAR_LAM))[0] = expf(s0) - expf(s1) + 0.2f; }
}

__device__ __forceinline__ void resid_row(const Frame& F, int row, const float* xold, const float* gpost, bool last) {
    const float* mr = (const float*)(F.ws + WS_M) + (size_t)row * DM; float* xn = xrow_ptr(F, row);
    f32x4 mv[8]; float ss = 0.f;
#pragma unroll
    for (int j = 0; j < 8; ++j) { mv[j] = *(const f32x4*)(mr + 4 * F.lane + 256 * j); ss += (mv[j][0] * mv[j][0] + mv[j][1] * mv[j][1]) + (mv[j][2] * mv[j][2] + mv[j][3] * mv[j][3]); }
    const float rm = px_rsq(wave_sum(ss) * (1.0f / DM) + EPSN);
    float s2 = 0.f; bf16* xb = (bf16*)(F.ws + WS_XB) + (size_t)row * DM;
#pragma unroll
    for (int j = 0; j < 8; ++j) { const int c = 4 * F.lane + 256 * j; const f32x4 xo = *(const f32x4*)(xold + c), gp = *(const f32x4*)(gpost + c);
        const f32x4 x = xo + mv[j] * rm * gp; *(f32x4*)(xn + c) = x; s2 += (x[0] * x[0] + x[1] * x[1]) + (x[2] * x[2] + x[3] * x[3]);
        if (!last) { u32x2 w; w.x = pk2(x[0], x[1]); w.y = pk2(x[2], x[3]); *(u32x2*)(xb + c) = w; } }
    s2 = wave_sum(s2);
    if (!last && F.lane == 0) ((float*)(F.ws + WS_RS))[row] = px_rsq(s2 * (1.0f / DM) + EPSN);
}
__device__ __forceinline__ void resid_phase(const Frame& F, const float* gpost, bool first, bool last) {
    const int gw = F.vcu * NWAVES + F.wave, NGW = F.G * NWAVES;
    for (int row = gw; row < NREAL; row += NGW) { if (!EMU_UNIT_OK(row)) continue;
        if (last && row >= META0 && row < SMP0) continue;
        resid_row(F, row, first ? x0row_ptr(F, row) : (const float*)xrow_ptr(F, row), gpost, last); }
}

struct ConvSeg { int kind, b, r0g, nrows, s0; };
__device__ __forceinline__ f32x2 conv_in(const Frame& F, const ConvSeg& sg, int i, int ch) {
    const bf16* Gb = (const bf16*)(F.ws + WS_G);
    if (i >= 0) { const unsigned w = *(const unsigned*)(Gb + (size_t)(sg.r0g + i) * 1024 + ch); return (f32x2){bf_lo(w), bf_hi(w)}; }
    if (sg.kind == 0) { const int s = sg.s0 + i;
        if (s >= 0) { const unsigned w = *(const unsigned*)(Gb + (size_t)(sg.r0g + i) * 1024 + ch); return (f32x2){bf_lo(w), bf_hi(w)}; }
        if (s >= -NMETA) { const unsigned w = *(const unsigned*)(Gb + (size_t)(META0 + NMETA + s) * 1024 + ch); return (f32x2){bf_lo(w), bf_hi(w)}; }
        return (f32x2){0.f, 0.f}; }
    if (sg.kind == 2) { const float* st = F.fin(I_SCONV) + ((size_t)sg.b * 30 + (30 + i)) * 1024 + ch; return (f32x2){st[0], st[1]}; }
    return (f32x2){0.f, 0.f};
}
__device__ __forceinline__ void conv_unit(const Frame& F, const ConvSeg& sg) {
    const int ch = 2 * F.tid;
    LAS float* red = (LAS float*)(F.lds + RING_OFF);
    f32x2 w[31];
#pragma unroll
    for (int j = 0; j < 31; ++j) w[j] = *(const f32x2*)(F.fin(I_CW) + (size_t)j * 1024 + ch);
    const f32x2 cb = *(const f32x2*)(F.fin(I_CB) + ch), lg = *(const f32x2*)(F.fin(I_CLG) + ch), lb = *(const f32x2*)(F.fin(I_CLB) + ch);
    bf16* OC = (bf16*)(F.ws + WS_OC);
    for (int q0 = 0; q0 < sg.nrows; q0 += 8) {
        f32x2 acc[8];
#pragma unroll
        for (int o = 0; o < 8; ++o) acc[o] = cb;
#pragma unroll
        for (int ii0 = 0; ii0 < 40; ii0 += 4) {
            f32x2 xs[4];
            int ib = q0 - 30 + ii0; PX_OPAQUE_S(ib);
#pragma unroll
            for (int k = 0; k < 4; ++k) { const int i = ib + k; xs[k] = (ii0 + k < 38 && i < sg.nrows) ? conv_in(F, sg, i, ch) : (f32x2){0.f, 0.f}; }
#pragma unroll
            for (int k = 0; k < 4; ++k)
#pragma unroll
                for (int o = 0; o < 8; ++o) { const int j = ii0 + k - o; if (j >= 0 && j <= 30) acc[o] = acc[o] + w[j] * xs[k]; }
            asm volatile("" ::: "memory");
        }
        LAS float* rp = red + ((q0 >> 3) & 1) * 128;
#pragma unroll
        for (int o = 0; o < 8; ++o) { const float s1 = wave_sum(acc[o][0] + acc[o][1]), s2 = wave_sum(acc[o][0] * acc[o][0] + acc[o][1] * acc[o][1]);
            if (F.lane == 0) { rp[(o * 8 + F.wave) * 2] = s1; rp[(o * 8 + F.wave) * 2 + 1] = s2; } }
        px_block_sync();
#pragma unroll
        for (int o = 0; o < 8; ++o) { if (q0 + o >= sg.nrows) continue;
            float s1 = 0.f, s2 = 0.f;
#pragma unroll
            for (int wv = 0; wv < 8; ++wv) { s1 += rp[(o * 8 + wv) * 2]; s2 += rp[(o * 8 + wv) * 2 + 1]; }
            const float mean = s1 * (1.0f / 1024.f), var = s2 * (1.0f / 1024.f) - mean * mean, rstd = px_rsq(var + EPSN);
            const float y0 = (acc[o][0] - mean) * rstd * lg[0] + lb[0], y1 = (acc[o][1] - mean) * rstd * lg[1] + lb[1];
            *(unsigned*)(OC + (size_t)(sg.r0g + q0 + o) * DM + 1024 + ch) = pk2(siluf_(y0), siluf_(y1)); }
    }
    px_block_sync();
    if (sg.kind == 2) {
        for (int r = 0; r < 26; ++r) *(f32x2*)(F.out + OFF_CS + ((size_t)sg.b * 30 + r) * 1024 + ch) = *(const f32x2*)(F.fin(I_SCONV) + ((size_t)sg.b * 30 + r + 4) * 1024 + ch); }
}
constexpr int CONV_UNITS = NBATCH * 64 + 1 + 8;
__device__ __forceinline__ void conv_phase_unit(const Frame& F, int u) {
    ConvSeg sg;
    if (u < NBATCH * 64) { sg.kind = 0; sg.b = u >> 6; sg.s0 = (u & 63) * 32; sg.r0g = sg.b * SEQ + sg.s0; sg.nrows = 32; }
    else if (u == NBATCH * 64) { sg.kind = 1; sg.b = 0; sg.s0 = 0; sg.r0g = META0; sg.nrows = NMETA; }
    else { sg.kind = 2; sg.b = u - NBATCH * 64 - 1; sg.s0 = 0; sg.r0g = SMP0 + 4 * sg.b; sg.nrows = 4; }
    conv_unit(F, sg);
}
constexpr int SSM_HROW = 272, SSM_HWAVE = 32 * SSM_HROW;
__device__ __forceinline__ void ssm_run(const Frame& F, int g, int r0g, int nsteps, f32x2& h, bool do_y) {
    const int lane = F.lane, l31 = lane & 31, hh = lane >> 5, l15 = lane & 15, l4 = lane >> 4;
    const bf16* U = (const bf16*)(F.ws + WS_U); bf16* Y = (bf16*)(F.ws + WS_Y);
    const bf16* BBT = (const bf16*)(F.ws + WS_PAR + PAR_BBT) + (size_t)g * 2048; const bf16* CCT = (const bf16*)(F.ws + WS_PAR + PAR_CCT) + (size_t)g * 2048;
    bf16x8 bbf[4], ccf[4];
#pragma unroll
    for (int cb = 0; cb < 4; ++cb) { bbf[cb] = *(const bf16x8*)(BBT + ((cb * 32 + l31) * 16 + 8 * hh)); ccf[cb] = *(const bf16x8*)(CCT + l15 * 128 + cb * 32 + 8 * l4); }
    const f32x2 ab = ((const f32x2*)(F.ws + WS_PAR + PAR_ABAR))[g * 64 + lane];
    const float dg = F.fin(I_SD)[g * 16 + l15];
    LAS unsigned char* Hl = F.lds + RING_OFF + F.wave * SSM_HWAVE;
    float hr = h[0], hi = h[1];
    for (int t0 = 0; t0 < nsteps; t0 += 32) {
        bf16x8 af = (bf16x8){0, 0, 0, 0, 0, 0, 0, 0};
        if (t0 + l31 < nsteps) af = *(const bf16x8*)(U + (size_t)(r0g + t0 + l31) * DM + 16 * g + 8 * hh);
        const f32x16 z = {0.f, 0.f, 0.f, 0.f, 0.f, 0.f, 0.f, 0.f, 0.f, 0.f, 0.f, 0.f, 0.f, 0.f, 0.f, 0.f};
        const f32x16 d0 = px_mfma32(af, bbf[0], z), d1 = px_mfma32(af, bbf[1], z), d2 = px_mfma32(af, bbf[2], z), d3 = px_mfma32(af, bbf[3], z);
        float re_e[16], re_o[16], im_e[16], im_o[16];
#pragma unroll
        for (int rg = 0; rg < 16; ++rg) { px_swap32(d0[rg], d2[rg], re_e[rg], re_o[rg]); px_swap32(d1[rg], d3[rg], im_e[rg], im_o[rg]); }
#pragma unroll
        for (int q = 0; q < 4; ++q)
#pragma unroll
            for (int s = 0; s < 2; ++s)
#pragma unroll
                for (int i = 0; i < 4; ++i) { const int rg = 4 * q + i, t = 8 * q + 4 * s + i;
                    const float br = s ? re_o[rg] : re_e[rg], bi = s ? im_o[rg] : im_e[rg];
                    const float nr = ab[0] * hr - ab[1] * hi + br, ni = ab[0] * hi + ab[1] * hr + bi;
                    if (t0 + t < nsteps) { hr = nr; hi = ni; }
                    if (do_y) *(LAS unsigned*)(Hl + t * SSM_HROW + 4 * lane) = pk2(nr, ni); }
        if (do_y) {
            px_wave_sync();
#pragma unroll
            for (int mb = 0; mb < 2; ++mb) {
                f32x4 ya = {0.f, 0.f, 0.f, 0.f};
#pragma unroll
                for (int ks = 0; ks < 4; ++ks) { const bf16x8 hf = *(const LAS bf16x8*)(Hl + (16 * mb + l15) * SSM_HROW + (ks * 32 + 8 * l4) * 2); ya = px_mfma16(hf, ccf[ks], ya); }
#pragma unroll
                for (int r = 0; r < 4; ++r) { const int t = 16 * mb + 4 * l4 + r;
                    if (t0 + t < nsteps) { const size_t off = (size_t)(r0g + t0 + t) * DM + 16 * g + l15; const float y = ya[r] + dg * bf2f(U[off]); Y[off] = (bf16)f2bf(gelu_tanh(y)); } }
            }
            px_wave_sync();
        }
    }
    h[0] = hr; h[1] = hi;
}
__device__ __forceinline__ f32x2 cmul(f32x2 a, f32x2 b) { return (f32x2){a[0] * b[0] - a[1] * b[1], a[0] * b[1] + a[1] * b[0]}; }
constexpr int S1_MAIN = NBATCH * 7 * 16, S1_UNITS = S1_MAIN + 16 + 8 * 16, S2_UNITS = NBATCH * 8 * 16;
__device__ __forceinline__ void ssm_pass1_unit(const Frame& F, int bu) {
    f32x2* E = (f32x2*)(F.ws + WS_SSME); f32x2* EM = E + (size_t)NBATCH * 8 * 128 * 64;
    if (bu < S1_MAIN) { const int g = (bu & 15) * 8 + F.wave, k = (bu >> 4) % 7, b = (bu >> 4) / 7; f32x2 h = {0.f, 0.f};
        ssm_run(F, g, b * SEQ + 256 * k, 256, h, false); E[((size_t)(b * 8 + k) * 128 + g) * 64 + F.lane] = h; }
    else if (bu < S1_MAIN + 16) { const int g = (bu - S1_MAIN) * 8 + F.wave; f32x2 h = {0.f, 0.f}; ssm_run(F, g, META0, NMETA, h, true); EM[g * 64 + F.lane] = h; }
    else { const int v = bu - S1_MAIN - 16, bs = v >> 4, g = (v & 15) * 8 + F.wave; const size_t si = ((size_t)bs * 128 + g) * 64 + F.lane;
        f32x2 h = {F.fin(I_SSRE)[si], F.fin(I_SSIM)[si]}; ssm_run(F, g, SMP0 + 4 * bs, 4, h, true); F.out[OFF_SRS + si] = h[0]; F.out[OFF_SIS + si] = h[1]; }
}
__device__ __forceinline__ void ssm_pass2_unit(const Frame& F, int bu) {
    const f32x2* E = (const f32x2*)(F.ws + WS_SSME); const f32x2* EM = E + (size_t)NBATCH * 8 * 128 * 64; const f32x2* PW = (const f32x2*)(F.ws + WS_PAR + PAR_PW);
    const int g = (bu & 15) * 8 + F.wave, k = (bu >> 4) & 7, b = bu >> 7;
    f32x2 h = cmul(PW[(g * 9 + k) * 64 + F.lane], EM[g * 64 + F.lane]);
    for (int j = 0; j < k; ++j) h = h + cmul(PW[(g * 9 + (k - 1 - j)) * 64 + F.lane], E[((size_t)(b * 8 + j) * 128 + g) * 64 + F.lane]);
    ssm_run(F, g, b * SEQ + 256 * k, 256, h, true);
    if (k == 7) { const size_t si = ((size_t)b * 128 + g) * 64 + F.lane; F.out[OFF_SRP + si] = h[0]; F.out[OFF_SIP + si] = h[1]; }
}

__device__ __forceinline__ void meta_attn(const Frame& F) {
    const int h = F.wave, lane = F.lane, j = lane & 15, dp = lane >> 4;
    const bf16* Qb = (const bf16*)(F.ws + WS_Q); const bf16* Kb = (const bf16*)(F.ws + WS_KB); const bf16* Vb = (const bf16*)(F.ws + WS_VB); bf16* OC = (bf16*)(F.ws + WS_OC);
    const float lam = ((const float*)(F.ws + WS_PAR + PAR_LAM))[0], sl2 = exp2f(-(float)(h + 1)) * 1.4426950408889634f;
    const f32x2 sg = *(const f32x2*)(F.fin(I_SUBG) + 2 * lane);
    for (int q = 0; q < NMETA; ++q) {
        float on[2][2];
#pragma unroll
        for (int m = 0; m < 2; ++m) {
            const bf16* qp = Qb + (size_t)(META0 + q) * 1024 + (2 * h + m) * 64 + 16 * dp; const bf16* kp = Kb + (size_t)j * 1024 + (2 * h + m) * 64 + 16 * dp;
            float s = 0.f;
#pragma unroll
            for (int e = 0; e < 16; ++e) s += bf2f(qp[e]) * bf2f(kp[e]);
            s += px_shfl_xor(s, 16); s += px_shfl_xor(s, 32);
            s = (j <= q) ? s + sl2 * (float)j : -INFINITY;
            float mx = s;
#pragma unroll
            for (int o = 1; o < 16; o <<= 1) mx = fmaxf(mx, px_shfl_xor(mx, o));
            const float p = px_exp2(s - mx); float l = p;
#pragma unroll
            for (int o = 1; o < 16; o <<= 1) l += px_shfl_xor(l, o);
            float o0 = 0.f, o1 = 0.f;
#pragma unroll
            for (int jj = 0; jj < 16; ++jj) { const float pj = px_shfl(p, jj); const unsigned vv = *(const unsigned*)(Vb + (size_t)jj * 1024 + h * 128 + 2 * lane); o0 += pj * bf_lo(vv); o1 += pj * bf_hi(vv); }
            const float il = 1.0f / l; on[m][0] = o0 * il; on[m][1] = o1 * il;
        }
        const float c0 = on[0][0] - lam * on[1][0], c1 = on[0][1] - lam * on[1][1];
        const float rstd = px_rsq(wave_sum(c0 * c0 + c1 * c1) * (1.0f / 128.f) + EPSN) * 0.8f;
        *(unsigned*)(OC + (size_t)(META0 + q) * DM + h * 128 + 2 * lane) = pk2(c0 * rstd * sg[0], c1 * rstd * sg[1]);
    }
}
__device__ __forceinline__ void combine_row(const Frame& F, int row) {
    const bf16* O2 = (const bf16*)(F.ws + WS_O2) + (size_t)row * 2048; bf16* OC = (bf16*)(F.ws + WS_OC) + (size_t)row * DM;
    const int h = F.lane >> 3, sub = F.lane & 7; const float lam = ((const float*)(F.ws + WS_PAR + PAR_LAM))[0];
    const u32x4 a0 = *(const u32x4*)(O2 + (2 * h) * 128 + 16 * sub), a1 = *(const u32x4*)(O2 + (2 * h) * 128 + 16 * sub + 8);
    const u32x4 b0 = *(const u32x4*)(O2 + (2 * h + 1) * 128 + 16 * sub), b1 = *(const u32x4*)(O2 + (2 * h + 1) * 128 + 16 * sub + 8);
    float c[16]; float ss = 0.f;
#pragma unroll
    for (int i = 0; i < 4; ++i) { c[2 * i] = bf_lo(a0[i]) - lam * bf_lo(b0[i]); c[2 * i + 1] = bf_hi(a0[i]) - lam * bf_hi(b0[i]); c[8 + 2 * i] = bf_lo(a1[i]) - lam * bf_lo(b1[i]); c[8 + 2 * i + 1] = bf_hi(a1[i]) - lam * bf_hi(b1[i]); }
#pragma unroll
    for (int i = 0; i < 16; ++i) ss += c[i] * c[i];
    ss += px_shfl_xor(ss, 1); ss += px_shfl_xor(ss, 2); ss += px_shfl_xor(ss, 4);
    const float rstd = px_rsq(ss * (1.0f / 128.f) + EPSN) * 0.8f; const float* sg = F.fin(I_SUBG) + 16 * sub;
    u32x4 w0, w1;
#pragma unroll
    for (int i = 0; i < 4; ++i) { w0[i] = pk2(c[2 * i] * rstd * sg[2 * i], c[2 * i + 1] * rstd * sg[2 * i + 1]); w1[i] = pk2(c[8 + 2 * i] * rstd * sg[8 + 2 * i], c[8 + 2 * i + 1] * rstd * sg[8 + 2 * i + 1]); }
    *(u32x4*)(OC + h * 128 + 16 * sub) = w0; *(u32x4*)(OC + h * 128 + 16 * sub + 8) = w1;
}

typedef float f32x8 __attribute__((ext_vector_type(8)));
constexpr int DEC_UNITS = 8 * 8 * NSD, DEC_PPS = (PASTLEN / 16) / NSD, DEC_PPW = DEC_PPS / 8;
constexpr int DLDS_P = 0, DLDS_MRG = 8 * 64 * 2, DMRG_REC = 4 + 128;
static_assert(DEC_PPW <= 64 && DEC_PPW >= 1, "decode split");
__device__ __forceinline__ float u2f(unsigned u) { return __builtin_bit_cast(float, u); }
__device__ __forceinline__ u32x4 tobf8(u32x4 a, u32x4 b) { u32x4 w; w.x = px_cvtpk(u2f(a.x), u2f(a.y)); w.y = px_cvtpk(u2f(a.z), u2f(a.w)); w.z = px_cvtpk(u2f(b.x), u2f(b.y)); w.w = px_cvtpk(u2f(b.z), u2f(b.w)); return w; }
__device__ __forceinline__ float xrow16_max(float x) { float a, b; px_swap16(x, x, a, b); x = fmaxf(a, b); px_swap32(x, x, a, b); return fmaxf(a, b); }
__device__ __forceinline__ float xrow16_sum(float x) { float a, b; px_swap16(x, x, a, b); x = a + b; px_swap32(x, x, a, b); return a + b; }
__device__ __forceinline__ void decode_unit(const Frame& F, int u) {
    constexpr int XOR1 = 0xB1, XOR2 = 0x4E, XOR7 = 0x141, XOR8 = 0x128, ROR4 = 0x124;
    const int sp = u % NSD, h = (u / NSD) & 7, b = u / (NSD * 8);
    LAS float* lds = (LAS float*)(F.lds + RING_OFF);
    int lane_ = F.lane; PX_OPAQUE_V(lane_);
    const int lane = lane_, wave = F.wave, r = lane >> 4, c = lane & 15;
    const float sl2 = exp2f(-(float)(h + 1)) * 1.4426950408889634f;
    const float* ck = F.fin(I_CK); const float* cv = F.fin(I_CV); const int* pt = (const int*)F.in[I_PT];
    const bf16* Qb = (const bf16*)(F.ws + WS_Q);
    const int p0 = sp * DEC_PPS;
    int btv = 0;
    if (lane < DEC_PPW) { const int lp = p0 + wave + 8 * lane; btv = pt[b * NPAGE + (lp >> 3)] * 8 + (lp & 7); }
    const int mc = c >> 3;
    u32x4 qpk[4];
#pragma unroll
    for (int t = 0; t < 4; ++t) qpk[t] = *(const u32x4*)(Qb + (size_t)(SMP0 + 4 * b + t) * 1024 + (2 * h + mc) * 64 + 8 * (c & 7));
    const unsigned loffb = (unsigned)(r * 1024 + 8 * c) * 4u;
#define DEC_ISSUE(i_) do { const int phys_ = px_readlane(btv, (i_)); const float* kb_ = ck + (size_t)phys_ * (16 * 1024) + h * 128; const float* vb_ = cv + (size_t)phys_ * (16 * 1024) + h * 128; \
    _Pragma("unroll") for (int t_ = 0; t_ < 4; ++t_) { const unsigned o_ = loffb + (unsigned)t_ * 16384u; \
        Kn[t_][0] = px_bufload16(kb_, o_); Kn[t_][1] = px_bufload16(kb_, o_ + 16u); Vn[t_][0] = px_bufload16(vb_, o_); Vn[t_][1] = px_bufload16(vb_, o_ + 16u); } } while (0)
    u32x4 Kn[4][2], Vn[4][2];
    float m[2], l[2], acc[64];
#pragma unroll
    for (int j = 0; j < 2; ++j) { m[j] = -INFINITY; l[j] = 0.f; }
#pragma unroll
    for (int k = 0; k < 64; ++k) acc[k] = 0.f;
    DEC_ISSUE(0);
    for (int i = 0; i < DEC_PPW; ++i) {
        u32x4 Kc[4], Vc[4];
#pragma unroll
        for (int t = 0; t < 4; ++t) { Kc[t] = tobf8(Kn[t][0], Kn[t][1]); Vc[t] = tobf8(Vn[t][0], Vn[t][1]); }
        const int lp = p0 + wave + 8 * i;
        if (i + 1 < DEC_PPW) DEC_ISSUE(i + 1);
        float x[32];
#pragma unroll
        for (int t = 0; t < 4; ++t)
#pragma unroll
            for (int tq = 0; tq < 4; ++tq) { float d = 0.f;
#pragma unroll
                for (int k = 0; k < 4; ++k) d = px_dot2(Kc[t][k], qpk[tq][k], d);
                x[t * 8 + 2 * tq] = mc ? 0.f : d; x[t * 8 + 2 * tq + 1] = mc ? d : 0.f; }
#define TR_STEP(HALF, CTRL, BIT) _Pragma("unroll") for (int hx = 0; hx < (HALF); ++hx) _Pragma("unroll") for (int j = 0; j < 2; ++j) { \
      const float lo_ = x[hx * 2 + j], hi_ = x[(hx + (HALF)) * 2 + j]; const float t1_ = lo_ + px_dpp<CTRL>(lo_), t2_ = hi_ + px_dpp<CTRL>(hi_); \
      x[hx * 2 + j] = (c & (BIT)) ? t2_ : t1_; }
        TR_STEP(8, XOR8, 8) TR_STEP(4, XOR7, 4) TR_STEP(2, XOR2, 2) TR_STEP(1, XOR1, 1)
#undef TR_STEP
        const float bias = sl2 * (float)(lp * 16 + r + 4 * (c >> 2) - PASTLEN);
        float p[2], alpha[2];
#pragma unroll
        for (int j = 0; j < 2; ++j) {
            const float sc = x[j] + bias;
            float pm = sc; pm = fmaxf(pm, px_dpp<ROR4>(pm)); pm = fmaxf(pm, px_dpp<XOR8>(pm)); pm = xrow16_max(pm);
            const float mn = fmaxf(m[j], pm);
            alpha[j] = px_exp2(m[j] - mn); p[j] = px_exp2(sc - mn);
            l[j] = fmaf(l[j], alpha[j], p[j]); m[j] = mn;
        }
#pragma unroll
        for (int q4 = 0; q4 < 4; ++q4)
#pragma unroll
            for (int j = 0; j < 2; ++j) {
                const float al = q4 == 0 ? px_dpp<0x00>(alpha[j]) : q4 == 1 ? px_dpp<0x55>(alpha[j]) : q4 == 2 ? px_dpp<0xAA>(alpha[j]) : px_dpp<0xFF>(alpha[j]);
#pragma unroll
                for (int k = 0; k < 8; ++k) acc[(q4 * 2 + j) * 8 + k] *= al; }
        LAS float* prow = lds + DLDS_P + (wave * 4 + r) * 32;
#pragma unroll
        for (int j = 0; j < 2; ++j) prow[c * 2 + j] = p[j];
        px_wave_sync();
#pragma unroll
        for (int t = 0; t < 4; ++t) {
            const f32x4 pa = *(const LAS f32x4*)(prow + 8 * t), pb = *(const LAS f32x4*)(prow + 8 * t + 4);
            float vf[8];
#pragma unroll
            for (int k = 0; k < 4; ++k) { vf[2 * k] = bf_lo(Vc[t][k]); vf[2 * k + 1] = bf_hi(Vc[t][k]); }
#pragma unroll
            for (int g = 0; g < 8; ++g) { const float pg_ = g < 4 ? pa[g & 3] : pb[g & 3];
#pragma unroll
                for (int k = 0; k < 8; ++k) acc[g * 8 + k] = fmaf(pg_, vf[k], acc[g * 8 + k]); }
            asm volatile("" ::: "memory"); }
        px_wave_sync();
    }
#undef DEC_ISSUE
    int lane2 = lane; PX_OPAQUE_V(lane2);
    const int r2 = lane2 >> 4, c2 = lane2 & 15;
#pragma unroll
    for (int k = 0; k < 64; ++k) acc[k] = xrow16_sum(acc[k]);
#pragma unroll
    for (int j = 0; j < 2; ++j) { float t = l[j]; t += px_dpp<ROR4>(t); t += px_dpp<XOR8>(t); l[j] = xrow16_sum(t); }
    LAS float* mrg = lds + DLDS_MRG;
    if (r2 == 0) {
#pragma unroll
        for (int g = 0; g < 8; ++g) { LAS float* rec = mrg + (wave * 8 + g) * DMRG_REC;
#pragma unroll
            for (int k = 0; k < 8; k += 4) *(LAS f32x4*)(rec + 4 + 8 * c2 + k) = (f32x4){acc[g * 8 + k], acc[g * 8 + k + 1], acc[g * 8 + k + 2], acc[g * 8 + k + 3]};
            if (c2 == g / 2) { rec[0] = m[g % 2]; rec[1] = l[g % 2]; } } }
    px_block_sync();
    {
        const int g = wave, d0 = 2 * lane2;
        float M = -INFINITY;
#pragma unroll
        for (int w = 0; w < 8; ++w) M = fmaxf(M, mrg[(w * 8 + g) * DMRG_REC]);
        float L = 0.f, o0 = 0.f, o1 = 0.f;
#pragma unroll
        for (int w = 0; w < 8; ++w) { const LAS float* rec = mrg + (w * 8 + g) * DMRG_REC; const float lw = rec[1]; const float wt = px_exp2(rec[0] - M);
            L = fmaf(wt, lw, L); o0 = fmaf(wt, rec[4 + d0], o0); o1 = fmaf(wt, rec[4 + d0 + 1], o1); }
        float* dst = (float*)(F.ws + WS_DEC) + ((size_t)(((b * 8 + h) * NSD + sp) * 8 + g)) * DEC_REC;
        *(f32x2*)(dst + 4 + d0) = (f32x2){o0, o1};
        if (lane2 == 0) *(f32x2*)dst = (f32x2){M, L};
    }
    px_block_sync();
}
__device__ __forceinline__ void decode_combine(const Frame& F, int bh) {
    const int b = bh >> 3, h = bh & 7, lane = F.lane, d0 = 2 * lane;
    const float lam = ((const float*)(F.ws + WS_PAR + PAR_LAM))[0], sl2 = exp2f(-(float)(h + 1)) * 1.4426950408889634f;
    const bf16* Qb = (const bf16*)(F.ws + WS_Q); const float* KS = F.out + OFF_KS; const float* VS = F.out + OFF_VS; bf16* OC = (bf16*)(F.ws + WS_OC);
    const f32x2 sg = *(const f32x2*)(F.fin(I_SUBG) + d0);
    float on[4][2][2];
#pragma unroll
    for (int g = 0; g < 8; ++g) { const int t = g >> 1, m = g & 1;
        const float* rec0 = (const float*)(F.ws + WS_DEC) + ((size_t)(((b * 8 + h) * NSD) * 8 + g)) * DEC_REC;
        float M = -INFINITY;
        for (int s = 0; s < NSD; ++s) M = fmaxf(M, rec0[(size_t)s * 8 * DEC_REC]);
        float sn[4];
        const float qv = bf2f(Qb[(size_t)(SMP0 + 4 * b + t) * 1024 + (2 * h + m) * 64 + lane]);
#pragma unroll
        for (int tp = 0; tp < 4; ++tp) { sn[tp] = -INFINITY; if (tp <= t) { sn[tp] = wave_sum(qv * KS[(size_t)(4 * b + tp) * 1024 + (2 * h + m) * 64 + lane]) + sl2 * (float)tp; M = fmaxf(M, sn[tp]); } }
        float L = 0.f, o0 = 0.f, o1 = 0.f;
        for (int s = 0; s < NSD; ++s) { const float* rec = rec0 + (size_t)s * 8 * DEC_REC; const float w = px_exp2(rec[0] - M); L = fmaf(w, rec[1], L); o0 = fmaf(w, rec[4 + d0], o0); o1 = fmaf(w, rec[4 + d0 + 1], o1); }
#pragma unroll
        for (int tp = 0; tp < 4; ++tp) if (tp <= t) { const float w = px_exp2(sn[tp] - M); const f32x2 vv = *(const f32x2*)(VS + (size_t)(4 * b + tp) * 1024 + h * 128 + d0); L += w; o0 = fmaf(w, vv[0], o0); o1 = fmaf(w, vv[1], o1); }
        const float il = 1.0f / L; on[t][m][0] = o0 * il; on[t][m][1] = o1 * il;
    }
#pragma unroll
    for (int t = 0; t < 4; ++t) { const float c0 = on[t][0][0] - lam * on[t][1][0], c1 = on[t][0][1] - lam * on[t][1][1];
        const float rstd = px_rsq(wave_sum(c0 * c0 + c1 * c1) * (1.0f / 128.f) + EPSN) * 0.8f;
        *(unsigned*)(OC + (size_t)(SMP0 + 4 * b + t) * DM + h * 128 + d0) = pk2(c0 * rstd * sg[0], c1 * rstd * sg[1]); }
}
#ifndef MK_N_LAUNCHES
#define MK_N_LAUNCHES 1
#endif
constexpr int N_PHASES = 18, N_LAUNCHES = MK_N_LAUNCHES;
#ifndef HOST_EMU
__device__ __forceinline__ void attn_main_units(const Frame& F, char* ldsc) {
    const attn_body::bf16* Q = (const attn_body::bf16*)(F.ws + WS_Q); const attn_body::bf16* K = (const attn_body::bf16*)(F.ws + WS_KB);
    const attn_body::bf16* V = (const attn_body::bf16*)(F.ws + WS_VB); attn_body::bf16* O = (attn_body::bf16*)(F.ws + WS_O2);
    for (int idx = F.vcu; idx < 1024; idx += F.G) {
        const int v = idx & 255, i = idx >> 8, combo = v >> 1, dh = combo & 1, hm = (combo >> 1) & 15, b = combo >> 5, ps = v & 1;
        const int qb = ps == 0 ? (i == 0 ? 0 : i == 1 ? 7 : i == 2 ? 1 : 6) : (i == 0 ? 2 : i == 1 ? 5 : i == 2 ? 3 : 4);
        const int h = hm >> 1;
        const float sl2 = __builtin_bit_cast(float, __builtin_amdgcn_readfirstlane(__builtin_bit_cast(int, exp2f(-(float)(h + 1)) * 1.4426950408889634f)));
        attn_body::attn_unit<8>(b * SEQ + qb * 256, b * KROWS, qb, hm * 64, (2 * h + dh) * 64, hm * 128 + dh * 64, sl2, Q, K, V, O, ldsc);
    }
}
#endif

__global__ void __launch_bounds__(NTHR, 2) mega_fwd(Args args) {
    PX_DYN_LDS(lds);
    Frame F;
    F.lds = (LAS unsigned char*)lds;
    F.tid = threadIdx.x; F.lane = F.tid & 63; F.wave = px_rfl(F.tid >> 6);
    F.G = gridDim.x; { const int bx = blockIdx.x; F.vcu = (F.G % 8 == 0) ? (bx % 8) * (F.G / 8) + bx / 8 : bx; }
    F.in = args.in; F.out = args.out; F.ws = args.ws;
    const int lo = args.ph_lo, hi = args.ph_hi;
#ifndef HOST_EMU
    volatile LAS unsigned* MISC = (volatile LAS unsigned*)(F.lds + MISC_OFF);
    for (int u = F.tid; u < (LDS_BYTES - LDSCTL_OFF) / 4; u += NTHR) ((LAS unsigned*)(F.lds + LDSCTL_OFF))[u] = 0u;
    __syncthreads();
    XcdBarrier bar; bar.bar = (unsigned*)(F.ws + WS_CTL) + CW_BAR; bar.x = 0; bar.st = nullptr;
    if (N_LAUNCHES == 1) bar = xcd_barrier_post((unsigned*)(F.ws + WS_CTL) + CW_BAR, MISC + 8);
#define GRID_BAR() do { if (N_LAUNCHES == 1) xcd_barrier(bar); } while (0)
#else
#define GRID_BAR() do { } while (0)
#endif
#ifdef PH_MASK
#define IN(k) ((((PH_MASK) >> (k)) & 1) && lo <= (k) && (k) < hi)
#else
#define IN(k) (lo <= (k) && (k) < hi)
#endif
#define SEAM(k) do { if (IN(k) && IN((k) + 1)) GRID_BAR(); } while (0)
#define FRESH() do { F.lane = px_lane_id(); F.tid = F.wave * 64 + F.lane; } while (0)
    const float* RS = (const float*)(F.ws + WS_RS);
    bf16* XB = (bf16*)(F.ws + WS_XB); float* MB = (float*)(F.ws + WS_M); bf16* HID = (bf16*)(F.ws + WS_HID); bf16* OC = (bf16*)(F.ws + WS_OC);

    if (IN(0)) { FRESH(); p0_prologue(F); } SEAM(0);
    if (IN(1)) { FRESH();
        pg8::Gemm g{XB, (const bf16*)(F.ws + WS_WIN0), MP, NIN0, DM}; pg8::StaticOrder S; S.init(MP, NIN0, F.G, (int)blockIdx.x);
        pg8::EpiIn0 E{RS, (bf16*)(F.ws + WS_Q), (bf16*)(F.ws + WS_KB), (bf16*)(F.ws + WS_VB), (bf16*)(F.ws + WS_G), F.out};
        pg8::gemm_phase<pg8::EpiIn0, pg8::StaticOrder, true, true>(F.lds + RING_OFF, g, S, E); } SEAM(1);
    if (IN(2)) { FRESH();
#ifndef PH2_MASK
#define PH2_MASK 15
#endif
#ifndef HOST_EMU
        if (PH2_MASK & 1) attn_main_units(F, (char*)lds + RING_OFF);
#endif
        FRESH();
        if (PH2_MASK & 2) for (int u = F.vcu; u < DEC_UNITS; u += F.G) if (EMU_UNIT_OK(u)) decode_unit(F, u);
        FRESH();
        if (PH2_MASK & 4) for (int u = F.vcu; u < CONV_UNITS; u += F.G) if (EMU_UNIT_OK(1000 + u)) conv_phase_unit(F, u);
        FRESH();
        if (PH2_MASK & 8) if (F.vcu == 255 % F.G && EMU_UNIT_OK(2000)) meta_attn(F);
    } SEAM(2);
    if (IN(3)) { FRESH();
        const int gw = F.vcu * NWAVES + F.wave, NGW = F.G * NWAVES;
        for (int row = gw; row < MAIN; row += NGW) if (EMU_UNIT_OK(row)) combine_row(F, row);
        for (int bh = gw; bh < 64; bh += NGW) if (EMU_UNIT_OK(10000 + bh)) decode_combine(F, bh);
    } SEAM(3);
    if (IN(4)) { FRESH();
        pg8::Gemm g{OC, (const bf16*)(F.ws + WS_WOUT0), MP, DM, DM}; pg8::StaticOrder S; S.init(MP, DM, F.G, (int)blockIdx.x);
        pg8::EpiF32 E{MB, DM}; pg8::gemm_phase<pg8::EpiF32, pg8::StaticOrder, true, true>(F.lds + RING_OFF, g, S, E); } SEAM(4);
    if (IN(5)) { FRESH(); resid_phase(F, F.fin(I_NMPOST), true, false); } SEAM(5);
    if (IN(6)) { FRESH();
        pg8::Gemm g{XB, (const bf16*)(F.ws + WS_WGU0), MP, NGU, DM}; pg8::StaticOrder S; S.init(MP, NGU, F.G, (int)blockIdx.x);
        pg8::EpiGU E{RS, HID}; pg8::gemm_phase<pg8::EpiGU, pg8::StaticOrder, true, true>(F.lds + RING_OFF, g, S, E); } SEAM(6);
    if (IN(7)) { FRESH();
        pg8::Gemm g{HID, (const bf16*)(F.ws + WS_WD0), MP, DM, DFF}; pg8::StaticOrder S; S.init(MP, DM, F.G, (int)blockIdx.x);
        pg8::EpiF32 E{MB, DM}; pg8::gemm_phase<pg8::EpiF32, pg8::StaticOrder, true, true>(F.lds + RING_OFF, g, S, E); } SEAM(7);
    if (IN(8)) { FRESH(); resid_phase(F, F.fin(I_NFPOST), false, false); } SEAM(8);
    if (IN(9)) { FRESH();
        pg8::Gemm g{XB, (const bf16*)(F.ws + WS_WIN1), MP, DM, DM}; pg8::StaticOrder S; S.init(MP, DM, F.G, (int)blockIdx.x);
        pg8::EpiU E{RS, (bf16*)(F.ws + WS_U)}; pg8::gemm_phase<pg8::EpiU, pg8::StaticOrder, true, true>(F.lds + RING_OFF, g, S, E); } SEAM(9);
    if (IN(10)) { FRESH(); for (int u = F.vcu; u < S1_UNITS; u += F.G) if (EMU_UNIT_OK(u)) ssm_pass1_unit(F, u); } SEAM(10);
    if (IN(11)) { FRESH(); for (int u = F.vcu; u < S2_UNITS; u += F.G) if (EMU_UNIT_OK(u)) ssm_pass2_unit(F, u); } SEAM(11);
    if (IN(12)) { FRESH();
        pg8::Gemm g{(const bf16*)(F.ws + WS_Y), (const bf16*)(F.ws + WS_WGLU), MP, DM, DM}; pg8::StaticOrder S; S.init(MP, DM, F.G, (int)blockIdx.x);
        pg8::EpiGlu E{(const bf16*)(F.ws + WS_Y), (bf16*)(F.ws + WS_Y2)}; pg8::gemm_phase<pg8::EpiGlu, pg8::StaticOrder, true, true>(F.lds + RING_OFF, g, S, E); } SEAM(12);
    if (IN(13)) { FRESH();
        pg8::Gemm g{(const bf16*)(F.ws + WS_Y2), (const bf16*)(F.ws + WS_WOUT1), MP, DM, DM}; pg8::StaticOrder S; S.init(MP, DM, F.G, (int)blockIdx.x);
        pg8::EpiF32 E{MB, DM}; pg8::gemm_phase<pg8::EpiF32, pg8::StaticOrder, true, true>(F.lds + RING_OFF, g, S, E); } SEAM(13);
    if (IN(14)) { FRESH(); resid_phase(F, F.fin(I_NMPOST) + DM, false, false); } SEAM(14);
    if (IN(15)) { FRESH();
        pg8::Gemm g{XB, (const bf16*)(F.ws + WS_WGU1), MP, NGU, DM}; pg8::StaticOrder S; S.init(MP, NGU, F.G, (int)blockIdx.x);
        pg8::EpiGU E{RS, HID}; pg8::gemm_phase<pg8::EpiGU, pg8::StaticOrder, true, true>(F.lds + RING_OFF, g, S, E); } SEAM(15);
    if (IN(16)) { FRESH();
        pg8::Gemm g{HID, (const bf16*)(F.ws + WS_WD1), MP, DM, DFF}; pg8::StaticOrder S; S.init(MP, DM, F.G, (int)blockIdx.x);
        pg8::EpiF32 E{MB, DM}; pg8::gemm_phase<pg8::EpiF32, pg8::StaticOrder, true, true>(F.lds + RING_OFF, g, S, E); } SEAM(16);
    if (IN(17)) { FRESH(); resid_phase(F, F.fin(I_NFPOST) + DM, false, true); }
#undef IN
#undef SEAM
#undef FRESH
#undef GRID_BAR
}

#ifndef HOST_EMU
extern "C" void kernel_launch(void* const* d_in, const int* in_sizes, int n_in, void* d_out, int out_size, void* d_ws, size_t ws_size, hipStream_t stream) {
    static int grid = 0;
    if (grid == 0) {
        if (n_in != N_IN || (size_t)out_size != OUT_TOTAL || ws_size < WS_END) { fprintf(stderr, "kernel_launch: unexpected problem (n_in %d, out %d, ws %zu)\n", n_in, out_size, ws_size); grid = -1; return; }
        int dev = 0, cus = 0, per_cu = 0;
        if (hipGetDevice(&dev) != hipSuccess || hipDeviceGetAttribute(&cus, hipDeviceAttributeMultiprocessorCount, dev) != hipSuccess) { grid = -1; return; }
        if (hipFuncSetAttribute((const void*)mega_fwd, hipFuncAttributeMaxDynamicSharedMemorySize, LDS_BYTES) != hipSuccess) { fprintf(stderr, "kernel_launch: hipFuncSetAttribute failed\n"); grid = -1; return; }
        if (hipOccupancyMaxActiveBlocksPerMultiprocessor(&per_cu, (const void*)mega_fwd, NTHR, LDS_BYTES) != hipSuccess || per_cu < 1) { fprintf(stderr, "kernel_launch: occupancy query says %d\n", per_cu); }
        (void)hipGetLastError();
        grid = cus;
    }
    if (grid < 0) return;
    if (hipMemsetAsync((char*)d_ws + WS_CTL, 0, CTL_ZERO_BYTES, stream) != hipSuccess) return;
    Args a{};
    for (int i = 0; i < N_IN; ++i) a.in[i] = d_in[i];
    a.out = (float*)d_out; a.ws = (unsigned char*)d_ws;
    for (int li = 0; li < N_LAUNCHES; ++li) {
        a.ph_lo = (N_LAUNCHES == 1) ? 0 : li; a.ph_hi = (N_LAUNCHES == 1) ? N_PHASES : li + 1;
        hipLaunchKernelGGL(mega_fwd, dim3(grid), dim3(NTHR), LDS_BYTES, stream, a);
        const hipError_t le = hipPeekAtLastError();
        if (le != hipSuccess) { fprintf(stderr, "kernel_launch: launch %d failed: %s\n", li, hipGetErrorName(le)); break; }
    }
}
#endif
```

Baseline: 2.617 ms.

## Defer weight transposition into idle phases, add skinny GEMM for decode rows, retile helpers

Weight bf16 transposition moves out of the prologue and is dealt to blocks left idle during later GEMM phases. Each main GEMM now covers only the prompt rows, and a separate split-K skinny MFMA path handles the meta/sample rows. The transpose tile widens to 64 columns with vectorized loads and an XOR-swizzled LDS layout. Other changes prefetch the SSM input and cache it in LDS, spread SSM parameter setup across waves, and parallelize the decode combine across waves. This adds repeat loops for phase timing and more complex scheduling, with a risk of ordering hazards on the deferred weights.

```diff
diff --git a/kernel.hip b/kernel.hip
--- a/kernel.hip
+++ b/kernel.hip
@@ -696,32 +696,36 @@
 }
 
 __device__ __forceinline__ void wt_item(const float* W, int Nsrc, int srccol0, const float* scale, int k0, bf16* WT, int K, int dstrow0, LAS float* scr, int lane) {
-#pragma unroll 8
-    for (int i = 0; i < 32; ++i) { const int kk = 2 * i + (lane >> 5); float v = W[(size_t)(k0 + kk) * Nsrc + srccol0 + (lane & 31)]; if (scale) v *= scale[k0 + kk]; scr[kk * 33 + (lane & 31)] = v; }
+    const int kr = lane >> 4, nq = lane & 15;
+    f32x4 v[16];
+#pragma unroll
+    for (int i = 0; i < 16; ++i) v[i] = *(const f32x4*)(W + (size_t)(k0 + 4 * i + kr) * Nsrc + srccol0 + 4 * nq);
+#pragma unroll
+    for (int i = 0; i < 16; ++i) { const int k = 4 * i + kr; const float sc = scale ? scale[k0 + k] : 1.0f; *(LAS f32x4*)(scr + k * 64 + ((4 * nq) ^ (8 * (k >> 3)))) = v[i] * sc; }
     px_wave_sync();
     const int c = lane & 7;
 #pragma unroll
-    for (int j = 0; j < 4; ++j) { const int n = (lane >> 3) + 8 * j; const LAS float* s = scr + (8 * c) * 33 + n;
-        u32x4 o; o.x = pk2(s[0 * 33], s[1 * 33]); o.y = pk2(s[2 * 33], s[3 * 33]); o.z = pk2(s[4 * 33], s[5 * 33]); o.w = pk2(s[6 * 33], s[7 * 33]);
+    for (int j = 0; j < 8; ++j) { const int n = (lane >> 3) + 8 * j; const LAS float* s = scr + (8 * c) * 64 + (n ^ (8 * c));
+        u32x4 o; o.x = px_cvtpk(s[0 * 64], s[1 * 64]); o.y = px_cvtpk(s[2 * 64], s[3 * 64]); o.z = px_cvtpk(s[4 * 64], s[5 * 64]); o.w = px_cvtpk(s[6 * 64], s[7 * 64]);
         *(u32x4*)(WT + (size_t)(dstrow0 + n) * K + k0 + 8 * c) = o; }
     px_wave_sync();
 }
-constexpr int WI_IN0 = (DM / 64) * (NIN0 / 32), WI_SQ = (DM / 64) * (DM / 32), WI_GU = (DM / 64) * (NGU / 32), WI_D = (DFF / 64) * (DM / 32);
+constexpr int WI_IN0 = (DM / 64) * (NIN0 / 64), WI_SQ = (DM / 64) * (DM / 64), WI_GU = (DM / 64) * (NGU / 64), WI_D = (DFF / 64) * (DM / 64);
 constexpr int WI_TOTAL = WI_IN0 + 4 * WI_SQ + 2 * WI_GU + 2 * WI_D;
 __device__ __forceinline__ void p0_weight_item(const Frame& F, int it, LAS float* scr) {
     int r = it;
-    if (r < WI_IN0) { const int nb = r % (NIN0 / 32), kb = r / (NIN0 / 32), n0 = nb * 32; int sc;
+    if (r < WI_IN0) { const int nb = r % (NIN0 / 64), kb = r / (NIN0 / 64), n0 = nb * 64; int sc;
         if (n0 < 3072) sc = n0; else { const int j = (n0 - 3072) >> 8, o = (n0 - 3072) & 255; sc = (o < 128) ? 3072 + 128 * j + o : 4096 + 128 * j + (o - 128); }
         wt_item(F.fin(I_WIN0), NIN0, sc, F.fin(I_NMPRE), kb * 64, (bf16*)(F.ws + WS_WIN0), DM, n0, scr, F.lane); return; } r -= WI_IN0;
-    if (r < WI_SQ) { wt_item(F.fin(I_WOUT0), DM, (r % 64) * 32, nullptr, (r / 64) * 64, (bf16*)(F.ws + WS_WOUT0), DM, (r % 64) * 32, scr, F.lane); return; } r -= WI_SQ;
-    if (r < WI_SQ) { wt_item(F.fin(I_WIN1), DM, (r % 64) * 32, F.fin(I_NMPRE) + DM, (r / 64) * 64, (bf16*)(F.ws + WS_WIN1), DM, (r % 64) * 32, scr, F.lane); return; } r -= WI_SQ;
-    if (r < WI_SQ) { wt_item(F.fin(I_WGLU), DM, (r % 64) * 32, nullptr, (r / 64) * 64, (bf16*)(F.ws + WS_WGLU), DM, (r % 64) * 32, scr, F.lane); return; } r -= WI_SQ;
-    if (r < WI_SQ) { wt_item(F.fin(I_WOUT1), DM, (r % 64) * 32, nullptr, (r / 64) * 64, (bf16*)(F.ws + WS_WOUT1), DM, (r % 64) * 32, scr, F.lane); return; } r -= WI_SQ;
-    if (r < 2 * WI_GU) { const int l = r / WI_GU; r -= l * WI_GU; const int nb = r % (NGU / 32), kb = r / (NGU / 32), n0 = nb * 32, j = n0 >> 8, o = n0 & 255;
+    if (r < WI_SQ) { wt_item(F.fin(I_WOUT0), DM, (r % 32) * 64, nullptr, (r / 32) * 64, (bf16*)(F.ws + WS_WOUT0), DM, (r % 32) * 64, scr, F.lane); return; } r -= WI_SQ;
+    if (r < WI_SQ) { wt_item(F.fin(I_WIN1), DM, (r % 32) * 64, F.fin(I_NMPRE) + DM, (r / 32) * 64, (bf16*)(F.ws + WS_WIN1), DM, (r % 32) * 64, scr, F.lane); return; } r -= WI_SQ;
+    if (r < WI_SQ) { wt_item(F.fin(I_WGLU), DM, (r % 32) * 64, nullptr, (r / 32) * 64, (bf16*)(F.ws + WS_WGLU), DM, (r % 32) * 64, scr, F.lane); return; } r -= WI_SQ;
+    if (r < WI_SQ) { wt_item(F.fin(I_WOUT1), DM, (r % 32) * 64, nullptr, (r / 32) * 64, (bf16*)(F.ws + WS_WOUT1), DM, (r % 32) * 64, scr, F.lane); return; } r -= WI_SQ;
+    if (r < 2 * WI_GU) { const int l = r / WI_GU; r -= l * WI_GU; const int nb = r % (NGU / 64), kb = r / (NGU / 64), n0 = nb * 64, j = n0 >> 8, o = n0 & 255;
         const float* W = (o < 128 ? F.fin(I_WG) : F.fin(I_WU)) + (size_t)l * DM * DFF;
         wt_item(W, DFF, 128 * j + (o & 127), F.fin(I_NFPRE) + l * DM, kb * 64, (bf16*)(F.ws + (l ? WS_WGU1 : WS_WGU0)), DM, n0, scr, F.lane); return; } r -= 2 * WI_GU;
-    { const int l = r / WI_D; r -= l * WI_D; const int nb = r % 64, kb = r / 64;
-        wt_item(F.fin(I_WD) + (size_t)l * DFF * DM, DM, nb * 32, nullptr, kb * 64, (bf16*)(F.ws + (l ? WS_WD1 : WS_WD0)), DFF, nb * 32, scr, F.lane); }
+    { const int l = r / WI_D; r -= l * WI_D; const int nb = r % 32, kb = r / 32;
+        wt_item(F.fin(I_WD) + (size_t)l * DFF * DM, DM, nb * 64, nullptr, kb * 64, (bf16*)(F.ws + (l ? WS_WD1 : WS_WD0)), DFF, nb * 64, scr, F.lane); }
 }
 __device__ __forceinline__ void row_to_xb(const Frame& F, const float* xr, int row) {
     bf16* xb = (bf16*)(F.ws + WS_XB) + (size_t)row * DM; float* rs = (float*)(F.ws + WS_RS);
@@ -750,9 +754,7 @@
         CCT[c * 128 + 2 * p] = (bf16)f2bf(F.fin(I_CRE)[(g * 16 + c) * 64 + p]); CCT[c * 128 + 2 * p + 1] = (bf16)f2bf(-F.fin(I_CIM)[(g * 16 + c) * 64 + p]); }
 }
 __device__ __forceinline__ void p0_prologue(const Frame& F) {
-    LAS float* scr = (LAS float*)(F.lds + RING_OFF + F.wave * 16384);
     const int gw = F.vcu * NWAVES + F.wave, NGW = F.G * NWAVES;
-    for (int it = gw; it < WI_TOTAL; it += NGW) { if (!EMU_UNIT_OK(it)) continue; p0_weight_item(F, it, scr); }
     for (int row = gw; row < MP; row += NGW) { if (!EMU_UNIT_OK(WI_TOTAL + row)) continue;
         if (row < NREAL) row_to_xb(F, x0row_ptr(F, row), row);
         else { bf16* xb = (bf16*)(F.ws + WS_XB) + (size_t)row * DM; for (int j = 0; j < 4; ++j) *(u32x4*)(xb + 8 * F.lane + 512 * j) = (u32x4){0u, 0u, 0u, 0u}; if (F.lane == 0) ((float*)(F.ws + WS_RS))[row] = 0.f; } }
@@ -760,9 +762,8 @@
         const int b = r / (TPREF - NMETA), j = NMETA + r % (TPREF - NMETA);
         bf16* kb = (bf16*)(F.ws + WS_KB) + (size_t)(b * KROWS + j) * 1024; bf16* vb = (bf16*)(F.ws + WS_VB) + (size_t)(b * KROWS + j) * 1024;
         for (int q = 0; q < 2; ++q) { *(u32x4*)(kb + 8 * F.lane + 512 * q) = (u32x4){0u, 0u, 0u, 0u}; *(u32x4*)(vb + 8 * F.lane + 512 * q) = (u32x4){0u, 0u, 0u, 0u}; } }
-    const int gt = F.vcu * NTHR + F.tid, NGT = F.G * NTHR;
-    for (int gp = gt; gp < 8192; gp += NGT) if (EMU_UNIT_OK(WI_TOTAL + MP + 1024 + gp)) p0_ssm_params(F, gp);
-    if (gt == 0 && EMU_UNIT_OK(WI_TOTAL + MP + 1024 + 8192)) {
+    for (int w = gw; w < 128 * NWAVES; w += NGW) if ((w % NWAVES) == 0 && EMU_UNIT_OK(WI_TOTAL + MP + 1024 + (w / NWAVES) * 64)) p0_ssm_params(F, (w / NWAVES) * 64 + F.lane);
+    if (gw == 0 && F.lane == 0 && EMU_UNIT_OK(WI_TOTAL + MP + 1024 + 8192)) {
         const float* lq = F.fin(I_LQ); const float* lk = F.fin(I_LK); float s0 = 0.f, s1 = 0.f;
         for (int i = 0; i < 64; ++i) { s0 += lq[i] * lk[i]; s1 += lq[64 + i] * lk[64 + i]; }
         ((float*)(F.ws + WS_PAR + PAR_LAM))[0] = expf(s0) - expf(s1) + 0.2f; }
@@ -850,7 +851,7 @@
     else { sg.kind = 2; sg.b = u - NBATCH * 64 - 1; sg.s0 = 0; sg.r0g = SMP0 + 4 * sg.b; sg.nrows = 4; }
     conv_unit(F, sg);
 }
-constexpr int SSM_HROW = 272, SSM_HWAVE = 32 * SSM_HROW;
+constexpr int SSM_HROW = 272, SSM_HWAVE = 32 * SSM_HROW + 1024;
 __device__ __forceinline__ void ssm_run(const Frame& F, int g, int r0g, int nsteps, f32x2& h, bool do_y) {
     const int lane = F.lane, l31 = lane & 31, hh = lane >> 5, l15 = lane & 15, l4 = lane >> 4;
     const bf16* U = (const bf16*)(F.ws + WS_U); bf16* Y = (bf16*)(F.ws + WS_Y);
@@ -860,11 +861,14 @@
     for (int cb = 0; cb < 4; ++cb) { bbf[cb] = *(const bf16x8*)(BBT + ((cb * 32 + l31) * 16 + 8 * hh)); ccf[cb] = *(const bf16x8*)(CCT + l15 * 128 + cb * 32 + 8 * l4); }
     const f32x2 ab = ((const f32x2*)(F.ws + WS_PAR + PAR_ABAR))[g * 64 + lane];
     const float dg = F.fin(I_SD)[g * 16 + l15];
-    LAS unsigned char* Hl = F.lds + RING_OFF + F.wave * SSM_HWAVE;
+    LAS unsigned char* Hl = F.lds + RING_OFF + F.wave * SSM_HWAVE; LAS unsigned char* Ul = Hl + 32 * SSM_HROW;
     float hr = h[0], hi = h[1];
+    const bf16x8 zf = (bf16x8){0, 0, 0, 0, 0, 0, 0, 0};
+    bf16x8 afn = (l31 < nsteps) ? *(const bf16x8*)(U + (size_t)(r0g + l31) * DM + 16 * g + 8 * hh) : zf;
     for (int t0 = 0; t0 < nsteps; t0 += 32) {
-        bf16x8 af = (bf16x8){0, 0, 0, 0, 0, 0, 0, 0};
-        if (t0 + l31 < nsteps) af = *(const bf16x8*)(U + (size_t)(r0g + t0 + l31) * DM + 16 * g + 8 * hh);
+        const bf16x8 af = afn;
+        afn = (t0 + 32 + l31 < nsteps) ? *(const bf16x8*)(U + (size_t)(r0g + t0 + 32 + l31) * DM + 16 * g + 8 * hh) : zf;
+        if (do_y) *(LAS bf16x8*)(Ul + l31 * 32 + 16 * hh) = af;
         const f32x16 z = {0.f, 0.f, 0.f, 0.f, 0.f, 0.f, 0.f, 0.f, 0.f, 0.f, 0.f, 0.f, 0.f, 0.f, 0.f, 0.f};
         const f32x16 d0 = px_mfma32(af, bbf[0], z), d1 = px_mfma32(af, bbf[1], z), d2 = px_mfma32(af, bbf[2], z), d3 = px_mfma32(af, bbf[3], z);
         float re_e[16], re_o[16], im_e[16], im_o[16];
@@ -889,7 +893,7 @@
                 for (int ks = 0; ks < 4; ++ks) { const bf16x8 hf = *(const LAS bf16x8*)(Hl + (16 * mb + l15) * SSM_HROW + (ks * 32 + 8 * l4) * 2); ya = px_mfma16(hf, ccf[ks], ya); }
 #pragma unroll
                 for (int r = 0; r < 4; ++r) { const int t = 16 * mb + 4 * l4 + r;
-                    if (t0 + t < nsteps) { const size_t off = (size_t)(r0g + t0 + t) * DM + 16 * g + l15; const float y = ya[r] + dg * bf2f(U[off]); Y[off] = (bf16)f2bf(gelu_tanh(y)); } }
+                    if (t0 + t < nsteps) { const size_t off = (size_t)(r0g + t0 + t) * DM + 16 * g + l15; const float y = ya[r] + dg * bf2f(*(const LAS bf16*)(Ul + t * 32 + 2 * l15)); Y[off] = (bf16)f2bf(gelu_tanh(y)); } }
             }
             px_wave_sync();
         }
@@ -1083,41 +1087,88 @@
     px_block_sync();
 }
 __device__ __forceinline__ void decode_combine(const Frame& F, int bh) {
-    const int b = bh >> 3, h = bh & 7, lane = F.lane, d0 = 2 * lane;
+    const int b = bh >> 3, h = bh & 7, lane = F.lane, d0 = 2 * lane, g = F.wave, t = g >> 1, m = g & 1;
     const float lam = ((const float*)(F.ws + WS_PAR + PAR_LAM))[0], sl2 = exp2f(-(float)(h + 1)) * 1.4426950408889634f;
     const bf16* Qb = (const bf16*)(F.ws + WS_Q); const float* KS = F.out + OFF_KS; const float* VS = F.out + OFF_VS; bf16* OC = (bf16*)(F.ws + WS_OC);
-    const f32x2 sg = *(const f32x2*)(F.fin(I_SUBG) + d0);
-    float on[4][2][2];
-#pragma unroll
-    for (int g = 0; g < 8; ++g) { const int t = g >> 1, m = g & 1;
+    LAS float* cmb = (LAS float*)(F.lds + RING_OFF);
+    {
         const float* rec0 = (const float*)(F.ws + WS_DEC) + ((size_t)(((b * 8 + h) * NSD) * 8 + g)) * DEC_REC;
         float M = -INFINITY;
         for (int s = 0; s < NSD; ++s) M = fmaxf(M, rec0[(size_t)s * 8 * DEC_REC]);
         float sn[4];
         const float qv = bf2f(Qb[(size_t)(SMP0 + 4 * b + t) * 1024 + (2 * h + m) * 64 + lane]);
 #pragma unroll
-        for (int tp = 0; tp < 4; ++tp) { sn[tp] = -INFINITY; if (tp <= t) { sn[tp] = wave_sum(qv * KS[(size_t)(4 * b + tp) * 1024 + (2 * h + m) * 64 + lane]) + sl2 * (float)tp; M = fmaxf(M, sn[tp]); } }
+        for (int tp = 0; tp < 4; ++tp) { const float sc = wave_sum(qv * KS[(size_t)(4 * b + tp) * 1024 + (2 * h + m) * 64 + lane]) + sl2 * (float)tp; sn[tp] = (tp <= t) ? sc : -INFINITY; M = fmaxf(M, sn[tp]); }
         float L = 0.f, o0 = 0.f, o1 = 0.f;
         for (int s = 0; s < NSD; ++s) { const float* rec = rec0 + (size_t)s * 8 * DEC_REC; const float w = px_exp2(rec[0] - M); L = fmaf(w, rec[1], L); o0 = fmaf(w, rec[4 + d0], o0); o1 = fmaf(w, rec[4 + d0 + 1], o1); }
 #pragma unroll
-        for (int tp = 0; tp < 4; ++tp) if (tp <= t) { const float w = px_exp2(sn[tp] - M); const f32x2 vv = *(const f32x2*)(VS + (size_t)(4 * b + tp) * 1024 + h * 128 + d0); L += w; o0 = fmaf(w, vv[0], o0); o1 = fmaf(w, vv[1], o1); }
-        const float il = 1.0f / L; on[t][m][0] = o0 * il; on[t][m][1] = o1 * il;
-    }
-#pragma unroll
-    for (int t = 0; t < 4; ++t) { const float c0 = on[t][0][0] - lam * on[t][1][0], c1 = on[t][0][1] - lam * on[t][1][1];
+        for (int tp = 0; tp < 4; ++tp) { const float w = px_exp2(sn[tp] - M); const f32x2 vv = *(const f32x2*)(VS + (size_t)(4 * b + tp) * 1024 + h * 128 + d0); L += w; o0 = fmaf(w, vv[0], o0); o1 = fmaf(w, vv[1], o1); }
+        const float il = 1.0f / L; *(LAS f32x2*)(cmb + g * 128 + d0) = (f32x2){o0 * il, o1 * il};
+    }
+    px_block_sync();
+    if (F.wave < 4) { const int tt = F.wave; const f32x2 a = *(const LAS f32x2*)(cmb + (2 * tt) * 128 + d0), bq = *(const LAS f32x2*)(cmb + (2 * tt + 1) * 128 + d0);
+        const f32x2 sg = *(const f32x2*)(F.fin(I_SUBG) + d0);
+        const float c0 = a[0] - lam * bq[0], c1 = a[1] - lam * bq[1];
         const float rstd = px_rsq(wave_sum(c0 * c0 + c1 * c1) * (1.0f / 128.f) + EPSN) * 0.8f;
-        *(unsigned*)(OC + (size_t)(SMP0 + 4 * b + t) * DM + h * 128 + d0) = pk2(c0 * rstd * sg[0], c1 * rstd * sg[1]); }
-}
+        *(unsigned*)(OC + (size_t)(SMP0 + 4 * b + tt) * DM + h * 128 + d0) = pk2(c0 * rstd * sg[0], c1 * rstd * sg[1]); }
+    px_block_sync();
+}
+template <class Epi>
+__device__ __forceinline__ void skinny_unit(const Frame& F, const bf16* Ae, const bf16* Bt, int K, int n0, const Epi& E) {
+    const int lane = F.lane, l15 = lane & 15, l4 = lane >> 4, wave = F.wave;
+    const int kw = K >> 3, kbeg = wave * kw, nst = kw >> 5;
+    f32x4 acc[4];
+#pragma unroll
+    for (int nb = 0; nb < 4; ++nb) acc[nb] = (f32x4){0.f, 0.f, 0.f, 0.f};
+    const bf16* w0 = Bt + (size_t)(n0 + l15) * K + kbeg + 8 * l4;
+    const bf16* a0 = Ae + (size_t)l15 * K + kbeg + 8 * l4;
+    for (int s0 = 0; s0 < nst; s0 += 4) {
+        bf16x8 wf[4], af[4][4];
+#pragma unroll
+        for (int q = 0; q < 4; ++q) { const int ks = (s0 + q < nst ? s0 + q : nst - 1) * 32; wf[q] = *(const bf16x8*)(w0 + ks);
+#pragma unroll
+            for (int nb = 0; nb < 4; ++nb) af[q][nb] = *(const bf16x8*)(a0 + (size_t)nb * 16 * K + ks); }
+#pragma unroll
+        for (int q = 0; q < 4; ++q) if (s0 + q < nst) {
+#pragma unroll
+            for (int nb = 0; nb < 4; ++nb) acc[nb] = px_mfma16(wf[q], af[q][nb], acc[nb]); }
+    }
+    LAS float* red = (LAS float*)(F.lds + RING_OFF);
+#pragma unroll
+    for (int nb = 0; nb < 4; ++nb)
+#pragma unroll
+        for (int r = 0; r < 4; ++r) red[(wave * 16 + 4 * l4 + r) * 64 + nb * 16 + l15] = acc[nb][r];
+    px_block_sync();
+#pragma unroll
+    for (int j = 0; j < 2; ++j) { const int idx = F.tid + NTHR * j, m = idx >> 6, er = idx & 63; float v0 = 0.f;
+#pragma unroll
+        for (int w = 0; w < 8; ++w) v0 += red[(w * 16 + m) * 64 + er];
+        if (er < NMETA + NSMP) E(er, n0 + m, v0); }
+    px_block_sync();
+}
+struct SkEpiF32 { float* M;
+    __device__ __forceinline__ void operator()(int er, int c, float v) const { M[(size_t)(META0 + er) * DM + c] = v; } };
+struct SkEpiU { const float* rs; bf16* U;
+    __device__ __forceinline__ void operator()(int er, int c, float v) const { const int row = META0 + er; U[(size_t)row * DM + c] = (bf16)f2bf(v * rs[row]); } };
+struct SkEpiGlu { const bf16* Y; bf16* Y2;
+    __device__ __forceinline__ void operator()(int er, int c, float v) const { const size_t o = (size_t)(META0 + er) * DM + c; Y2[o] = (bf16)f2bf(bf2f(Y[o]) * sigmoidf_(v)); } };
+template <class Epi>
+__device__ __forceinline__ void skinny_phase(const Frame& F, const bf16* A, const bf16* Bt, int N, int K, const Epi& E, int emu_base) {
+    const int nbu = N / 16;
+    for (int bu = (int)gridDim.x - 1 - (int)blockIdx.x; bu < nbu; bu += (int)gridDim.x) { if (!EMU_UNIT_OK(emu_base + bu)) continue;
+        skinny_unit(F, A + (size_t)META0 * K, Bt, K, 16 * bu, E); }
+}
+
 #ifndef MK_N_LAUNCHES
 #define MK_N_LAUNCHES 1
 #endif
 constexpr int N_PHASES = 18, N_LAUNCHES = MK_N_LAUNCHES;
 #ifndef HOST_EMU
-__device__ __forceinline__ void attn_main_units(const Frame& F, char* ldsc) {
+__device__ __forceinline__ void attn_main_units(const Frame& F, char* ldsc, int ja, int na) {
     const attn_body::bf16* Q = (const attn_body::bf16*)(F.ws + WS_Q); const attn_body::bf16* K = (const attn_body::bf16*)(F.ws + WS_KB);
     const attn_body::bf16* V = (const attn_body::bf16*)(F.ws + WS_VB); attn_body::bf16* O = (attn_body::bf16*)(F.ws + WS_O2);
-    for (int idx = F.vcu; idx < 1024; idx += F.G) {
-        const int v = idx & 255, i = idx >> 8, combo = v >> 1, dh = combo & 1, hm = (combo >> 1) & 15, b = combo >> 5, ps = v & 1;
+    for (int vi = 4 * ja; vi < 1024; vi = ((vi & 3) == 3) ? vi - 3 + 4 * na : vi + 1) {
+        const int v = vi >> 2, i = vi & 3, combo = v >> 1, dh = combo & 1, hm = (combo >> 1) & 15, b = combo >> 5, ps = v & 1;
         const int qb = ps == 0 ? (i == 0 ? 0 : i == 1 ? 7 : i == 2 ? 1 : 6) : (i == 0 ? 2 : i == 1 ? 5 : i == 2 ? 3 : 4);
         const int h = hm >> 1;
         const float sl2 = __builtin_bit_cast(float, __builtin_amdgcn_readfirstlane(__builtin_bit_cast(int, exp2f(-(float)(h + 1)) * 1.4426950408889634f)));
@@ -1126,6 +1177,7 @@
 }
 #endif
 
+__device__ __forceinline__ int px_opq(int x) { PX_OPAQUE_S(x); return x; }
 __global__ void __launch_bounds__(NTHR, 2) mega_fwd(Args args) {
     PX_DYN_LDS(lds);
     Frame F;
@@ -1150,64 +1202,89 @@
 #define IN(k) (lo <= (k) && (k) < hi)
 #endif
 #define SEAM(k) do { if (IN(k) && IN((k) + 1)) GRID_BAR(); } while (0)
+#ifndef REP_MASK
+#define REP_MASK 0
+#endif
+#define REPS(k) (1 + (((REP_MASK) >> (k)) & 1))
 #define FRESH() do { F.lane = px_lane_id(); F.tid = F.wave * 64 + F.lane; } while (0)
     const float* RS = (const float*)(F.ws + WS_RS);
     bf16* XB = (bf16*)(F.ws + WS_XB); float* MB = (float*)(F.ws + WS_M); bf16* HID = (bf16*)(F.ws + WS_HID); bf16* OC = (bf16*)(F.ws + WS_OC);
 
-    if (IN(0)) { FRESH(); p0_prologue(F); } SEAM(0);
-    if (IN(1)) { FRESH();
+    constexpr int IT_IN1 = WI_IN0 + WI_SQ, IT_GU0 = WI_IN0 + 4 * WI_SQ, IT_GU1 = IT_GU0 + WI_GU, IT_D0 = IT_GU0 + 2 * WI_GU, IT_D1 = IT_D0 + WI_D;
+#define WITEMS(first, n, wv, nwv, ebase) do { LAS float* scr_ = (LAS float*)(F.lds + RING_OFF + F.wave * 16384); \
+        for (int j_ = (wv); j_ < (n); j_ += (nwv)) if (EMU_UNIT_OK((ebase) + j_)) p0_weight_item(F, (first) + j_, scr_); } while (0)
+#define IDLE_DEAL(nwg) const int rem_ = (nwg) % F.G, nidle_ = rem_ ? F.G - rem_ : F.G, ci_ = (int)blockIdx.x - (rem_ ? rem_ : 0); const bool idle_ = ci_ >= 0; const int wv_ = ci_ * NWAVES + F.wave, nwv_ = nidle_ * NWAVES
+
+    if (IN(0)) _Pragma("nounroll") for (int rep_ = 0, nrep_ = (REPS(0) > 1 ? px_opq(REPS(0)) : 1); rep_ < nrep_; ++rep_) { FRESH();
+        const int gw = F.vcu * NWAVES + F.wave, NGW = F.G * NWAVES;
+        WITEMS(0, WI_IN0 + WI_SQ, gw, NGW, 0); WITEMS(IT_GU0, WI_GU, gw, NGW, IT_GU0); WITEMS(IT_D0, WI_D, gw, NGW, IT_D0);
+        p0_prologue(F); if (rep_ + 1 < nrep_) GRID_BAR(); } SEAM(0);
+    if (IN(1)) _Pragma("nounroll") for (int rep_ = 0, nrep_ = (REPS(1) > 1 ? px_opq(REPS(1)) : 1); rep_ < nrep_; ++rep_) { FRESH();
         pg8::Gemm g{XB, (const bf16*)(F.ws + WS_WIN0), MP, NIN0, DM}; pg8::StaticOrder S; S.init(MP, NIN0, F.G, (int)blockIdx.x);
         pg8::EpiIn0 E{RS, (bf16*)(F.ws + WS_Q), (bf16*)(F.ws + WS_KB), (bf16*)(F.ws + WS_VB), (bf16*)(F.ws + WS_G), F.out};
-        pg8::gemm_phase<pg8::EpiIn0, pg8::StaticOrder, true, true>(F.lds + RING_OFF, g, S, E); } SEAM(1);
-    if (IN(2)) { FRESH();
+        pg8::gemm_phase<pg8::EpiIn0, pg8::StaticOrder, true, true>(F.lds + RING_OFF, g, S, E);
+        FRESH();
+        { IDLE_DEAL((MP / 256) * (NIN0 / 256)); if (idle_) { WITEMS(IT_IN1, 3 * WI_SQ, wv_, nwv_, 200000 + IT_IN1); WITEMS(IT_GU1, WI_GU, wv_, nwv_, 200000 + IT_GU1); } } if (rep_ + 1 < nrep_) GRID_BAR(); } SEAM(1);
+    if (IN(2)) _Pragma("nounroll") for (int rep_ = 0, nrep_ = (REPS(2) > 1 ? px_opq(REPS(2)) : 1); rep_ < nrep_; ++rep_) { FRESH();
 #ifndef PH2_MASK
 #define PH2_MASK 15
 #endif
-#ifndef HOST_EMU
-        if (PH2_MASK & 1) attn_main_units(F, (char*)lds + RING_OFF);
-#endif
-        FRESH();
-        if (PH2_MASK & 2) for (int u = F.vcu; u < DEC_UNITS; u += F.G) if (EMU_UNIT_OK(u)) decode_unit(F, u);
-        FRESH();
+        const bool split = (F.G % 2 == 0);
         if (PH2_MASK & 4) for (int u = F.vcu; u < CONV_UNITS; u += F.G) if (EMU_UNIT_OK(1000 + u)) conv_phase_unit(F, u);
         FRESH();
         if (PH2_MASK & 8) if (F.vcu == 255 % F.G && EMU_UNIT_OK(2000)) meta_attn(F);
-    } SEAM(2);
-    if (IN(3)) { FRESH();
+#ifndef HOST_EMU
+        if ((PH2_MASK & 1) && (!split || (F.vcu & 1) == 0)) attn_main_units(F, (char*)lds + RING_OFF, split ? (F.vcu >> 1) : F.vcu, split ? (F.G >> 1) : F.G);
+#endif
+        FRESH();
+        if ((PH2_MASK & 2) && (!split || (F.vcu & 1) == 1)) for (int u = split ? (F.vcu >> 1) : F.vcu; u < DEC_UNITS; u += split ? (F.G >> 1) : F.G) if (EMU_UNIT_OK(u)) decode_unit(F, u);
+    if (rep_ + 1 < nrep_) GRID_BAR(); } SEAM(2);
+    if (IN(3)) _Pragma("nounroll") for (int rep_ = 0, nrep_ = (REPS(3) > 1 ? px_opq(REPS(3)) : 1); rep_ < nrep_; ++rep_) { FRESH();
         const int gw = F.vcu * NWAVES + F.wave, NGW = F.G * NWAVES;
         for (int row = gw; row < MAIN; row += NGW) if (EMU_UNIT_OK(row)) combine_row(F, row);
-        for (int bh = gw; bh < 64; bh += NGW) if (EMU_UNIT_OK(10000 + bh)) decode_combine(F, bh);
-    } SEAM(3);
-    if (IN(4)) { FRESH();
-        pg8::Gemm g{OC, (const bf16*)(F.ws + WS_WOUT0), MP, DM, DM}; pg8::StaticOrder S; S.init(MP, DM, F.G, (int)blockIdx.x);
-        pg8::EpiF32 E{MB, DM}; pg8::gemm_phase<pg8::EpiF32, pg8::StaticOrder, true, true>(F.lds + RING_OFF, g, S, E); } SEAM(4);
+        for (int bh = F.vcu; bh < 64; bh += F.G) if (EMU_UNIT_OK(10000 + bh)) decode_combine(F, bh);
+    if (rep_ + 1 < nrep_) GRID_BAR(); } SEAM(3);
+    if (IN(4)) _Pragma("nounroll") for (int rep_ = 0, nrep_ = (REPS(4) > 1 ? px_opq(REPS(4)) : 1); rep_ < nrep_; ++rep_) { FRESH();
+        pg8::Gemm g{OC, (const bf16*)(F.ws + WS_WOUT0), MAIN, DM, DM}; pg8::StaticOrder S; S.init(MAIN, DM, F.G, (int)blockIdx.x);
+        pg8::EpiF32 E{MB, DM}; pg8::gemm_phase<pg8::EpiF32, pg8::StaticOrder, true, true>(F.lds + RING_OFF, g, S, E);
+        FRESH(); SkEpiF32 SE{MB}; skinny_phase(F, OC, (const bf16*)(F.ws + WS_WOUT0), DM, DM, SE, 100000); if (rep_ + 1 < nrep_) GRID_BAR(); } SEAM(4);
     if (IN(5)) { FRESH(); resid_phase(F, F.fin(I_NMPOST), true, false); } SEAM(5);
-    if (IN(6)) { FRESH();
+    if (IN(6)) _Pragma("nounroll") for (int rep_ = 0, nrep_ = (REPS(6) > 1 ? px_opq(REPS(6)) : 1); rep_ < nrep_; ++rep_) { FRESH();
         pg8::Gemm g{XB, (const bf16*)(F.ws + WS_WGU0), MP, NGU, DM}; pg8::StaticOrder S; S.init(MP, NGU, F.G, (int)blockIdx.x);
-        pg8::EpiGU E{RS, HID}; pg8::gemm_phase<pg8::EpiGU, pg8::StaticOrder, true, true>(F.lds + RING_OFF, g, S, E); } SEAM(6);
-    if (IN(7)) { FRESH();
-        pg8::Gemm g{HID, (const bf16*)(F.ws + WS_WD0), MP, DM, DFF}; pg8::StaticOrder S; S.init(MP, DM, F.G, (int)blockIdx.x);
-        pg8::EpiF32 E{MB, DM}; pg8::gemm_phase<pg8::EpiF32, pg8::StaticOrder, true, true>(F.lds + RING_OFF, g, S, E); } SEAM(7);
+        pg8::EpiGU E{RS, HID}; pg8::gemm_phase<pg8::EpiGU, pg8::StaticOrder, true, true>(F.lds + RING_OFF, g, S, E);
+        FRESH();
+        { IDLE_DEAL((MP / 256) * (NGU / 256)); if (idle_) { WITEMS(IT_D1, WI_D, wv_, nwv_, 200000 + IT_D1); } } if (rep_ + 1 < nrep_) GRID_BAR(); } SEAM(6);
+    if (IN(7)) _Pragma("nounroll") for (int rep_ = 0, nrep_ = (REPS(7) > 1 ? px_opq(REPS(7)) : 1); rep_ < nrep_; ++rep_) { FRESH();
+        pg8::Gemm g{HID, (const bf16*)(F.ws + WS_WD0), MAIN, DM, DFF}; pg8::StaticOrder S; S.init(MAIN, DM, F.G, (int)blockIdx.x);
+        pg8::EpiF32 E{MB, DM}; pg8::gemm_phase<pg8::EpiF32, pg8::StaticOrder, true, true>(F.lds + RING_OFF, g, S, E);
+        FRESH(); SkEpiF32 SE{MB}; skinny_phase(F, HID, (const bf16*)(F.ws + WS_WD0), DM, DFF, SE, 100000); if (rep_ + 1 < nrep_) GRID_BAR(); } SEAM(7);
     if (IN(8)) { FRESH(); resid_phase(F, F.fin(I_NFPOST), false, false); } SEAM(8);
-    if (IN(9)) { FRESH();
-        pg8::Gemm g{XB, (const bf16*)(F.ws + WS_WIN1), MP, DM, DM}; pg8::StaticOrder S; S.init(MP, DM, F.G, (int)blockIdx.x);
-        pg8::EpiU E{RS, (bf16*)(F.ws + WS_U)}; pg8::gemm_phase<pg8::EpiU, pg8::StaticOrder, true, true>(F.lds + RING_OFF, g, S, E); } SEAM(9);
-    if (IN(10)) { FRESH(); for (int u = F.vcu; u < S1_UNITS; u += F.G) if (EMU_UNIT_OK(u)) ssm_pass1_unit(F, u); } SEAM(10);
-    if (IN(11)) { FRESH(); for (int u = F.vcu; u < S2_UNITS; u += F.G) if (EMU_UNIT_OK(u)) ssm_pass2_unit(F, u); } SEAM(11);
-    if (IN(12)) { FRESH();
-        pg8::Gemm g{(const bf16*)(F.ws + WS_Y), (const bf16*)(F.ws + WS_WGLU), MP, DM, DM}; pg8::StaticOrder S; S.init(MP, DM, F.G, (int)blockIdx.x);
-        pg8::EpiGlu E{(const bf16*)(F.ws + WS_Y), (bf16*)(F.ws + WS_Y2)}; pg8::gemm_phase<pg8::EpiGlu, pg8::StaticOrder, true, true>(F.lds + RING_OFF, g, S, E); } SEAM(12);
-    if (IN(13)) { FRESH();
-        pg8::Gemm g{(const bf16*)(F.ws + WS_Y2), (const bf16*)(F.ws + WS_WOUT1), MP, DM, DM}; pg8::StaticOrder S; S.init(MP, DM, F.G, (int)blockIdx.x);
-        pg8::EpiF32 E{MB, DM}; pg8::gemm_phase<pg8::EpiF32, pg8::StaticOrder, true, true>(F.lds + RING_OFF, g, S, E); } SEAM(13);
+    if (IN(9)) _Pragma("nounroll") for (int rep_ = 0, nrep_ = (REPS(9) > 1 ? px_opq(REPS(9)) : 1); rep_ < nrep_; ++rep_) { FRESH();
+        pg8::Gemm g{XB, (const bf16*)(F.ws + WS_WIN1), MAIN, DM, DM}; pg8::StaticOrder S; S.init(MAIN, DM, F.G, (int)blockIdx.x);
+        pg8::EpiU E{RS, (bf16*)(F.ws + WS_U)}; pg8::gemm_phase<pg8::EpiU, pg8::StaticOrder, true, true>(F.lds + RING_OFF, g, S, E);
+        FRESH(); SkEpiU SE{RS, (bf16*)(F.ws + WS_U)}; skinny_phase(F, XB, (const bf16*)(F.ws + WS_WIN1), DM, DM, SE, 100000); if (rep_ + 1 < nrep_) GRID_BAR(); } SEAM(9);
+    if (IN(10)) _Pragma("nounroll") for (int rep_ = 0, nrep_ = (REPS(10) > 1 ? px_opq(REPS(10)) : 1); rep_ < nrep_; ++rep_) { FRESH(); for (int u = F.vcu; u < S1_UNITS; u += F.G) if (EMU_UNIT_OK(u)) ssm_pass1_unit(F, u); if (rep_ + 1 < nrep_) GRID_BAR(); } SEAM(10);
+    if (IN(11)) _Pragma("nounroll") for (int rep_ = 0, nrep_ = (REPS(11) > 1 ? px_opq(REPS(11)) : 1); rep_ < nrep_; ++rep_) { FRESH(); for (int u = F.vcu; u < S2_UNITS; u += F.G) if (EMU_UNIT_OK(u)) ssm_pass2_unit(F, u); if (rep_ + 1 < nrep_) GRID_BAR(); } SEAM(11);
+    if (IN(12)) _Pragma("nounroll") for (int rep_ = 0, nrep_ = (REPS(12) > 1 ? px_opq(REPS(12)) : 1); rep_ < nrep_; ++rep_) { FRESH();
+        pg8::Gemm g{(const bf16*)(F.ws + WS_Y), (const bf16*)(F.ws + WS_WGLU), MAIN, DM, DM}; pg8::StaticOrder S; S.init(MAIN, DM, F.G, (int)blockIdx.x);
+        pg8::EpiGlu E{(const bf16*)(F.ws + WS_Y), (bf16*)(F.ws + WS_Y2)}; pg8::gemm_phase<pg8::EpiGlu, pg8::StaticOrder, true, true>(F.lds + RING_OFF, g, S, E);
+        FRESH(); SkEpiGlu SE{(const bf16*)(F.ws + WS_Y), (bf16*)(F.ws + WS_Y2)}; skinny_phase(F, (const bf16*)(F.ws + WS_Y), (const bf16*)(F.ws + WS_WGLU), DM, DM, SE, 100000); if (rep_ + 1 < nrep_) GRID_BAR(); } SEAM(12);
+    if (IN(13)) _Pragma("nounroll") for (int rep_ = 0, nrep_ = (REPS(13) > 1 ? px_opq(REPS(13)) : 1); rep_ < nrep_; ++rep_) { FRESH();
+        pg8::Gemm g{(const bf16*)(F.ws + WS_Y2), (const bf16*)(F.ws + WS_WOUT1), MAIN, DM, DM}; pg8::StaticOrder S; S.init(MAIN, DM, F.G, (int)blockIdx.x);
+        pg8::EpiF32 E{MB, DM}; pg8::gemm_phase<pg8::EpiF32, pg8::StaticOrder, true, true>(F.lds + RING_OFF, g, S, E);
+        FRESH(); SkEpiF32 SE{MB}; skinny_phase(F, (const bf16*)(F.ws + WS_Y2), (const bf16*)(F.ws + WS_WOUT1), DM, DM, SE, 100000); if (rep_ + 1 < nrep_) GRID_BAR(); } SEAM(13);
     if (IN(14)) { FRESH(); resid_phase(F, F.fin(I_NMPOST) + DM, false, false); } SEAM(14);
-    if (IN(15)) { FRESH();
+    if (IN(15)) _Pragma("nounroll") for (int rep_ = 0, nrep_ = (REPS(15) > 1 ? px_opq(REPS(15)) : 1); rep_ < nrep_; ++rep_) { FRESH();
         pg8::Gemm g{XB, (const bf16*)(F.ws + WS_WGU1), MP, NGU, DM}; pg8::StaticOrder S; S.init(MP, NGU, F.G, (int)blockIdx.x);
-        pg8::EpiGU E{RS, HID}; pg8::gemm_phase<pg8::EpiGU, pg8::StaticOrder, true, true>(F.lds + RING_OFF, g, S, E); } SEAM(15);
-    if (IN(16)) { FRESH();
-        pg8::Gemm g{HID, (const bf16*)(F.ws + WS_WD1), MP, DM, DFF}; pg8::StaticOrder S; S.init(MP, DM, F.G, (int)blockIdx.x);
-        pg8::EpiF32 E{MB, DM}; pg8::gemm_phase<pg8::EpiF32, pg8::StaticOrder, true, true>(F.lds + RING_OFF, g, S, E); } SEAM(16);
+        pg8::EpiGU E{RS, HID}; pg8::gemm_phase<pg8::EpiGU, pg8::StaticOrder, true, true>(F.lds + RING_OFF, g, S, E);
+ if (rep_ + 1 < nrep_) GRID_BAR(); } SEAM(15);
+    if (IN(16)) _Pragma("nounroll") for (int rep_ = 0, nrep_ = (REPS(16) > 1 ? px_opq(REPS(16)) : 1); rep_ < nrep_; ++rep_) { FRESH();
+        pg8::Gemm g{HID, (const bf16*)(F.ws + WS_WD1), MAIN, DM, DFF}; pg8::StaticOrder S; S.init(MAIN, DM, F.G, (int)blockIdx.x);
+        pg8::EpiF32 E{MB, DM}; pg8::gemm_phase<pg8::EpiF32, pg8::StaticOrder, true, true>(F.lds + RING_OFF, g, S, E);
+        FRESH(); SkEpiF32 SE{MB}; skinny_phase(F, HID, (const bf16*)(F.ws + WS_WD1), DM, DFF, SE, 100000); if (rep_ + 1 < nrep_) GRID_BAR(); } SEAM(16);
     if (IN(17)) { FRESH(); resid_phase(F, F.fin(I_NFPOST) + DM, false, true); }
+#undef WITEMS
+#undef IDLE_DEAL
 #undef IN
 #undef SEAM
 #undef FRESH
```

After: 2.204 ms. -15.8%, faster.
